# Optimization experiments

Hardware: AMD Instinct MI355X
Metric: run time of the kernel (lower is better)

## Reference

```python
"""Two layers of a hybrid decoder trunk with parallel gated token mixers.

Input  x: (BATCH, SEQ, D_MODEL) float32. Output: (BATCH, SEQ, D_MODEL).
Sixteen learned meta tokens are prepended. They sit at the end of a leading
partial block of length BLOCK, so the real tokens keep their block
boundaries. The meta tokens are dropped from the output. Each layer:
  h = RMSNorm_pre(x)
  one combined input projection -> [attn q,k,v,gate | ret q,k,v,gate |
                                    conv B,C,x,gate | 3 merge gates]
  A: sliding-window GQA (window 128) with per-head sinks + shared T5 bias
  B: multi-scale retention, chunkwise recurrent form
  C: short gated conv  B * conv3(C * x_in)
  each branch times SiLU(gate), projected to D_MODEL (stacked projection),
  merged by per-channel sigmoid gates, then one output projection
  x = x + RMSNorm_post(merged)
"""
import math
import jax, jax.numpy as jnp
from jax import lax
import numpy as np

D_MODEL = 1024
BATCH = 16
SEQ = 2048
DEPTH = 2

N_META = 16
BLOCK = 128
PAD_FRONT = BLOCK - N_META

ATT_HEADS = 8
ATT_KV_HEADS = 2
ATT_HEAD_DIM = 64
ATT_WIDTH = ATT_HEADS * ATT_HEAD_DIM
ATT_KV_WIDTH = ATT_KV_HEADS * ATT_HEAD_DIM
WINDOW = 128
N_BUCKETS = 32
MAX_EXACT = N_BUCKETS // 2
MAX_DISTANCE = 128

RET_HEADS = 4
RET_HEAD_DIM = 128
RET_WIDTH = RET_HEADS * RET_HEAD_DIM
ROT_BASE = 10000.0

CONV_WIDTH = 512
CONV_K = 3

N_BRANCH = 3
BRANCH_WIDTH = 512
SPLITS = (ATT_WIDTH, ATT_KV_WIDTH, ATT_KV_WIDTH, ATT_WIDTH,
          RET_WIDTH, RET_WIDTH, RET_WIDTH, RET_WIDTH,
          CONV_WIDTH, CONV_WIDTH, CONV_WIDTH, CONV_WIDTH,
          N_BRANCH * D_MODEL)
PROJ_WIDTH = 8448
RMS_EPS = 1e-6
GN_EPS = 1e-6
NEG_INF = -1e30


def _split_points():
    return [int(v) for v in np.cumsum(SPLITS)[:-1]]


def rms_norm(x, g):
    xf = x.astype(jnp.float32)
    y = xf * lax.rsqrt(jnp.mean(xf * xf, axis=-1, keepdims=True) + RMS_EPS)
    return (y * g.astype(jnp.float32)).astype(x.dtype)


def t5_causal_bucket(dist):
    n = jnp.maximum(dist, 0)
    nf = jnp.maximum(n, 1).astype(jnp.float32)
    large = MAX_EXACT + (jnp.log(nf / MAX_EXACT) / math.log(MAX_DISTANCE / MAX_EXACT)
                         * (N_BUCKETS - MAX_EXACT)).astype(jnp.int32)
    large = jnp.minimum(large, N_BUCKETS - 1)
    return jnp.where(n < MAX_EXACT, n, large)


def sliding_window_attention(q, k, v, sinks, rel_bias, valid):
    B, Lp = q.shape[0], q.shape[1]
    nc = Lp // BLOCK
    G = ATT_HEADS // ATT_KV_HEADS
    qb = q.reshape(B, nc, BLOCK, ATT_KV_HEADS, G, ATT_HEAD_DIM)

    def band(t):
        tb = t.reshape((B, nc, BLOCK) + t.shape[2:])
        prev = jnp.concatenate([jnp.zeros_like(tb[:, :1]), tb[:, :-1]], axis=1)
        return jnp.concatenate([prev, tb], axis=2)

    kb, vb = band(k), band(v)
    vblk = valid.reshape(nc, BLOCK)
    vprev = jnp.concatenate([jnp.zeros_like(vblk[:1]), vblk[:-1]], axis=0)
    valid_band = jnp.concatenate([vprev, vblk], axis=1)

    r = jnp.arange(BLOCK)[:, None]
    c = jnp.arange(2 * BLOCK)[None, :]
    dist = BLOCK + r - c
    in_window = (dist >= 0) & (dist < WINDOW)
    bias = rel_bias[t5_causal_bucket(dist)]
    bias = bias.reshape(BLOCK, 2 * BLOCK, ATT_KV_HEADS, G).transpose(2, 3, 0, 1).astype(jnp.float32)
    mask = in_window[None] & valid_band[:, None, :]

    s = jnp.einsum('bnqhgd,bnkhd->bnhgqk', qb, kb).astype(jnp.float32) * (ATT_HEAD_DIM ** -0.5) + bias
    s = jnp.where(mask[None, :, None, None], s, NEG_INF)
    sink = sinks.astype(jnp.float32).reshape(ATT_KV_HEADS, G)[None, None, :, :, None, None]
    m = jnp.maximum(jnp.max(s, axis=-1, keepdims=True), sink)
    p = jnp.exp(s - m)
    denom = jnp.sum(p, axis=-1, keepdims=True) + jnp.exp(sink - m)
    p = (p / denom).astype(v.dtype)
    o = jnp.einsum('bnhgqk,bnkhd->bnqhgd', p, vb)
    return o.reshape(B, Lp, ATT_WIDTH)


def rotate(t, pos):
    half = t.shape[-1] // 2
    theta = 1.0 / (ROT_BASE ** jnp.linspace(0.0, 1.0, half, dtype=jnp.float32))
    ang = pos.astype(jnp.float32)[:, None] * theta[None, :]
    cos = jnp.cos(ang)[None, :, None, :]
    sin = jnp.sin(ang)[None, :, None, :]
    t1, t2 = t[..., :half].astype(jnp.float32), t[..., half:].astype(jnp.float32)
    return jnp.concatenate([t1 * cos - t2 * sin, t1 * sin + t2 * cos], axis=-1).astype(t.dtype)


def retention(q, k, v, valid, pos):
    B, Lp = q.shape[0], q.shape[1]
    nc = Lp // BLOCK
    q = rotate(q, pos)
    k = rotate(k, pos) * (RET_HEAD_DIM ** -0.5)
    k = k * valid[None, :, None, None].astype(k.dtype)
    log_gamma = jnp.log1p(-(2.0 ** (-5.0 - jnp.arange(RET_HEADS, dtype=jnp.float32))))
    i = jnp.arange(BLOCK, dtype=jnp.float32)
    diff = i[:, None] - i[None, :]
    decay = jnp.where(diff[None] >= 0, jnp.exp(diff[None] * log_gamma[:, None, None]), 0.0)
    zeta = jnp.exp((BLOCK - 1 - i)[None, :] * log_gamma[:, None])
    xi = jnp.exp((i + 1)[None, :] * log_gamma[:, None])
    gamma_chunk = jnp.exp(BLOCK * log_gamma)[None, :, None, None]

    shp = (B, nc, BLOCK, RET_HEADS, RET_HEAD_DIM)
    qc, kc, vc = q.reshape(shp), k.reshape(shp), v.reshape(shp)
    inner_s = jnp.einsum('bnihd,bnjhd->bnhij', qc, kc) * decay
    inner = jnp.einsum('bnhij,bnjhe->bnihe', inner_s, vc)
    chunk_kv = jnp.einsum('bnjhd,bnjhe,hj->nbhde', kc, vc, zeta)

    def step(state, kv):
        return gamma_chunk * state + kv, state

    _, prev_states = lax.scan(step, jnp.zeros_like(chunk_kv[0]), chunk_kv)
    cross = jnp.einsum('bnihd,nbhde,hi->bnihe', qc, prev_states, xi)
    o = (inner + cross).astype(jnp.float32)
    mu = jnp.mean(o, axis=-1, keepdims=True)
    var = jnp.mean(jnp.square(o - mu), axis=-1, keepdims=True)
    o = (o - mu) * lax.rsqrt(var + GN_EPS)
    return o.reshape(B, Lp, RET_WIDTH).astype(q.dtype)


def short_conv_mixer(b_gate, c_gate, x_in, conv_w, valid):
    u = c_gate * x_in * valid[None, :, None].astype(x_in.dtype)
    y = lax.conv_general_dilated(u, conv_w[:, None, :].astype(u.dtype), window_strides=(1,),
                                 padding=[(CONV_K - 1, 0)],
                                 dimension_numbers=('NWC', 'WIO', 'NWC'),
                                 feature_group_count=CONV_WIDTH)
    return b_gate * y


def hybrid_layer(x, valid, pos, rel_bias, g_pre, w_in, conv_w, sinks, w_branch, w_out, g_post):
    B, Lp, _ = x.shape
    h = rms_norm(x, g_pre)
    proj = h @ w_in
    (aq, ak, av, ag, rq, rk, rv, rg, cb, cc, cx, cg, merge) = jnp.split(proj, _split_points(), axis=-1)

    ya = sliding_window_attention(aq.reshape(B, Lp, ATT_HEADS, ATT_HEAD_DIM),
                                  ak.reshape(B, Lp, ATT_KV_HEADS, ATT_HEAD_DIM),
                                  av.reshape(B, Lp, ATT_KV_HEADS, ATT_HEAD_DIM),
                                  sinks, rel_bias, valid) * jax.nn.silu(ag)
    yr = retention(rq.reshape(B, Lp, RET_HEADS, RET_HEAD_DIM),
                   rk.reshape(B, Lp, RET_HEADS, RET_HEAD_DIM),
                   rv.reshape(B, Lp, RET_HEADS, RET_HEAD_DIM), valid, pos) * jax.nn.silu(rg)
    yc = short_conv_mixer(cb, cc, cx, conv_w, valid) * jax.nn.silu(cg)

    branches = jnp.stack([ya, yr, yc], axis=2)
    branch_out = jnp.einsum('blgc,gcd->blgd', branches, w_branch)
    gates = jax.nn.sigmoid(merge.reshape(B, Lp, N_BRANCH, D_MODEL))
    mixed = jnp.sum(gates * branch_out, axis=2) @ w_out
    return x + rms_norm(mixed, g_post).astype(x.dtype)


def setup_inputs(seed: int = 0) -> dict:
    key = jax.random.key(seed)
    ks = jax.random.split(key, 10)
    f32 = jnp.float32
    x = jax.random.normal(ks[0], (BATCH, SEQ, D_MODEL), f32)
    meta_tokens = jax.random.normal(ks[1], (N_META, D_MODEL), f32)
    rel_bias = 0.1 * jax.random.normal(ks[2], (N_BUCKETS, ATT_HEADS), f32)
    norm_pre = 1.0 + 0.01 * jax.random.normal(ks[3], (DEPTH, D_MODEL), f32)
    w_in = jax.random.normal(ks[4], (DEPTH, D_MODEL, PROJ_WIDTH), f32) * (D_MODEL ** -0.5)
    conv_w = jax.random.normal(ks[5], (DEPTH, CONV_K, CONV_WIDTH), f32) * (CONV_K ** -0.5)
    attn_sinks = 0.5 * jax.random.normal(ks[6], (DEPTH, ATT_HEADS), f32)
    w_branch = jax.random.normal(ks[7], (DEPTH, N_BRANCH, BRANCH_WIDTH, D_MODEL), f32) * (BRANCH_WIDTH ** -0.5)
    w_out = jax.random.normal(ks[8], (DEPTH, D_MODEL, D_MODEL), f32) * (D_MODEL ** -0.5)
    norm_post = 1.0 + 0.01 * jax.random.normal(ks[9], (DEPTH, D_MODEL), f32)
    return {"x": x, "meta_tokens": meta_tokens, "rel_bias": rel_bias, "norm_pre": norm_pre,
            "w_in": w_in, "conv_w": conv_w, "attn_sinks": attn_sinks, "w_branch": w_branch,
            "w_out": w_out, "norm_post": norm_post}


def reference(x, meta_tokens, rel_bias, norm_pre, w_in, conv_w, attn_sinks, w_branch, w_out, norm_post):
    B, S, _ = x.shape
    pad = jnp.zeros((B, PAD_FRONT, D_MODEL), x.dtype)
    meta = jnp.broadcast_to(meta_tokens[None].astype(x.dtype), (B, N_META, D_MODEL))
    h = jnp.concatenate([pad, meta, x], axis=1)
    idx = jnp.arange(PAD_FRONT + N_META + S)
    valid = idx >= PAD_FRONT
    pos = idx - PAD_FRONT
    for l in range(DEPTH):
        h = hybrid_layer(h, valid, pos, rel_bias, norm_pre[l], w_in[l], conv_w[l],
                         attn_sinks[l], w_branch[l], w_out[l], norm_post[l])
    return h[:, PAD_FRONT + N_META:]
```

## Files before the change

### kernel.hip

```cpp
#include <hip/hip_runtime.h>
#include <cstdio>
#include <cstdint>
#include <cmath>
namespace pg8 {
#define PG8_LAS __attribute__((address_space(3)))
typedef unsigned short bf16_t;
typedef short bf16x8 __attribute__((ext_vector_type(8)));
typedef float f32x4 __attribute__((ext_vector_type(4)));
typedef unsigned u32x4 __attribute__((ext_vector_type(4)));
constexpr int BM = 256, BK = 64, HALF = 128, HTB = HALF * BK * 2  , STAGE_BYTES = 8 * HTB, NXCD = 8, WGM = 8;

__host__ __device__ __forceinline__ int lds_byte(int r, int c) { const int st = (r >> 4) * 2 + (c >> 5), rr = r & 15, cc = c & 31, ob = rr * 64 + cc * 2; return st * 1024 + (ob ^ (((ob >> 9) & 1) << 5)); }
__host__ __device__ __forceinline__ void stage_rc(int b, int& R, int& C) { const int st = b / 1024, sb = b % 1024, swz = sb ^ (((sb >> 9) & 1) << 5); R = (st >> 1) * 16 + swz / 64; C = (st & 1) * 32 + (swz % 64) / 2; }
__host__ __device__ __forceinline__ int perm32(int rho) { const int n = rho >> 4, i = rho & 15; return 8 * (i >> 2) + 4 * n + (i & 3); }

struct Unit { int pm, pn; };
struct Gemm { const bf16_t* A; const bf16_t* Bt; int M, N, K; };

struct StaticOrder {
    int nM, nN, nwg, G, c;
    __host__ __device__ void init(int M, int N, int G_, int c_) { nM = M / BM; nN = N / BM; nwg = nM * nN; G = G_; c = c_; }
    __host__ __device__ bool next(int i, Unit& u) const {
        const long L = (long)i * G + c; if (L >= nwg) return false;
        int wgid = (int)L; { const int q = nwg / NXCD, r = nwg % NXCD, xcd = wgid % NXCD, off = wgid / NXCD; wgid = (xcd < r ? xcd * (q + 1) : r * (q + 1) + (xcd - r) * q) + off; }
        const int nig = WGM * nN, gid = wgid / nig, fm = gid * WGM, gsz = (nM - fm) < WGM ? (nM - fm) : WGM;
        u.pm = fm + ((wgid % nig) % gsz); u.pn = (wgid % nig) / gsz; return true;
    }
    __device__ __forceinline__ void a_ready(const Unit&) const {}
    __device__ __forceinline__ void done(const Unit&) const {}
};


typedef __bf16 bf16x2n __attribute__((ext_vector_type(2))); typedef float f32x2n __attribute__((ext_vector_type(2)));
__device__ __forceinline__ unsigned cvt_pk_bf16(float lo, float hi) { const f32x2n v = {lo, hi}; return __builtin_bit_cast(unsigned, __builtin_convertvector(v, bf16x2n)); }
__device__ __forceinline__ float bflo(unsigned w) { return __uint_as_float(w << 16); }
__device__ __forceinline__ float bfhi(unsigned w) { return __uint_as_float(w & 0xffff0000u); }

struct EpiF32 {
    static constexpr bool PERM = false, AFTER_DRAIN = false, MID = false;
    float* C; int ldc;
    __device__ __forceinline__ void operator()(const f32x4 (&acc)[2][2][4][2], const Unit& u, int wr, int wc, int fr, int fq) const {
        const int row0 = u.pm * BM + wr * 64 + fr, col0 = u.pn * BM + wc * 32 + 4 * fq;
#pragma unroll
        for (int ai = 0; ai < 2; ++ai)
#pragma unroll
            for (int m = 0; m < 4; ++m) { float* rowp = C + (size_t)(row0 + ai * HALF + m * 16) * ldc + col0;
#pragma unroll
                for (int bj = 0; bj < 2; ++bj)
#pragma unroll
                    for (int n = 0; n < 2; ++n) *(f32x4*)(rowp + bj * HALF + n * 16) = acc[ai][bj][m][n]; }
    }
};
struct EpiBf16 {
    static constexpr bool PERM = true, AFTER_DRAIN = false, MID = false;
    bf16_t* O; int ldc;
    __device__ __forceinline__ void operator()(const f32x4 (&acc)[2][2][4][2], const Unit& u, int wr, int wc, int fr, int fq) const {
        const int row0 = u.pm * BM + wr * 64 + fr; const int col0 = u.pn * BM + wc * 32 + 8 * fq;
#pragma unroll
        for (int ai = 0; ai < 2; ++ai)
#pragma unroll
            for (int m = 0; m < 4; ++m) { bf16_t* rowp = O + (size_t)(row0 + ai * HALF + m * 16) * ldc + col0;
#pragma unroll
                for (int bj = 0; bj < 2; ++bj) { const f32x4 v0 = acc[ai][bj][m][0], v1 = acc[ai][bj][m][1];
                    u32x4 w; w.x = cvt_pk_bf16(v0[0], v0[1]); w.y = cvt_pk_bf16(v0[2], v0[3]); w.z = cvt_pk_bf16(v1[0], v1[1]); w.w = cvt_pk_bf16(v1[2], v1[3]);
                    *(u32x4*)(rowp + bj * HALF) = w; } }
    }
};
struct EpiGate {
    static constexpr bool PERM = true, AFTER_DRAIN = false, MID = true;
    static constexpr int LDG = 8448;
    bf16_t* O; int ldc; const bf16_t* G;
    __device__ __forceinline__ void scale(f32x4 (&acc)[2][2][4][2], const Unit& u, int which, int wr, int wc, int fr, int fq) const {
        unsigned off0 = ((unsigned)(u.pm * BM + wr * 64 + fr) * (unsigned)LDG + (unsigned)(u.pn * BM + wc * 32 + 8 * fq)) * 2u;
        asm volatile("" : "+v"(off0));
        const char* gb = (const char*)G + (size_t)((which == 3 ? 2 : which - 1) * 1024) * 2;
#pragma unroll
        for (int ai = 0; ai < 2; ++ai)
#pragma unroll
            for (int m = 0; m < 4; ++m) {
#pragma unroll
                for (int bj = 0; bj < 2; ++bj) {
                    const unsigned off = off0 + (unsigned)((ai * HALF + m * 16) * LDG * 2 + bj * HALF * 2);
                    const u32x4 wa = *(const u32x4*)(gb + off);
                    const u32x4 wb = *(const u32x4*)(gb + off + 2048);
                    float a[8] = {bflo(wa.x), bfhi(wa.x), bflo(wa.y), bfhi(wa.y), bflo(wa.z), bfhi(wa.z), bflo(wa.w), bfhi(wa.w)};
                    float b[8] = {bflo(wb.x), bfhi(wb.x), bflo(wb.y), bfhi(wb.y), bflo(wb.z), bfhi(wb.z), bflo(wb.w), bfhi(wb.w)};
                    float f[8];
#pragma unroll
                    for (int e = 0; e < 8; ++e) {
                        const float ea = __expf(-a[e]);
                        if (which == 3) f[e] = __builtin_amdgcn_rcpf(1.0f + ea);
                        else { const float eb = __expf(-b[e]); f[e] = (1.0f + eb) * __builtin_amdgcn_rcpf(1.0f + ea); }
                    }
                    f32x4 v0 = acc[ai][bj][m][0], v1 = acc[ai][bj][m][1];
                    v0[0] *= f[0]; v0[1] *= f[1]; v0[2] *= f[2]; v0[3] *= f[3]; v1[0] *= f[4]; v1[1] *= f[5]; v1[2] *= f[6]; v1[3] *= f[7];
                    acc[ai][bj][m][0] = v0; acc[ai][bj][m][1] = v1; }
                asm volatile("" ::: "memory"); }
    }
    __device__ __forceinline__ void mid(f32x4 (&acc)[2][2][4][2], const Unit& u, int which, int wr, int wc, int fr, int fq) const { scale(acc, u, which, wr, wc, fr, fq); }
    __device__ __forceinline__ void operator()(f32x4 (&acc)[2][2][4][2], const Unit& u, int wr, int wc, int fr, int fq) const {
        scale(acc, u, 3, wr, wc, fr, fq);
        const int row0 = u.pm * BM + wr * 64 + fr; const int col0 = u.pn * BM + wc * 32 + 8 * fq;
#pragma unroll
        for (int ai = 0; ai < 2; ++ai)
#pragma unroll
            for (int m = 0; m < 4; ++m) { bf16_t* rowp = O + (size_t)(row0 + ai * HALF + m * 16) * ldc + col0;
#pragma unroll
                for (int bj = 0; bj < 2; ++bj) { const f32x4 v0 = acc[ai][bj][m][0], v1 = acc[ai][bj][m][1];
                    u32x4 w; w.x = cvt_pk_bf16(v0[0], v0[1]); w.y = cvt_pk_bf16(v0[2], v0[3]); w.z = cvt_pk_bf16(v1[0], v1[1]); w.w = cvt_pk_bf16(v1[2], v1[3]);
                    *(u32x4*)(rowp + bj * HALF) = w; } }
    }
};
template <class Epi, class Sched, bool ALIGN_EPI = false, bool SP2 = false>
__device__ __forceinline__ void gemm_phase(PG8_LAS unsigned char* lds, const Gemm g, const Sched& S, const Epi& E, const int tid) {
    const int wid = __builtin_amdgcn_readfirstlane(tid >> 6), lane = tid & 63, wr = wid >> 2, wc = wid & 3, fr = lane & 15, fq = lane >> 4;
    const int K = g.K, nt = K / BK;
    unsigned voffA[2], voffB[2];
#pragma unroll
    for (int i = 0; i < 2; ++i) { int R, C; stage_rc(tid * 16 + i * 8192, R, C); const int Rb = Epi::PERM ? ((R & ~31) + perm32(R & 31)) : R;
        voffA[i] = (unsigned)(R * K + C) * 2u; voffB[i] = (unsigned)(Rb * K + C) * 2u; }
    const size_t kstep = (size_t)(BK * 2);
    const size_t hstep = (size_t)HALF * K * 2;
    const size_t tstep = 2 * hstep;
    const unsigned ldsw = (unsigned)wid * 1024u;
    const int aoff = lds_byte(wr * 64 + fr, fq * 8), boff = lds_byte(wc * 32 + fr, fq * 8);
#define PG8_SA(b, h) (((b) * 2 + (h)) * HTB)
#define PG8_SB(b, h) ((4 + (b) * 2 + (h)) * HTB)
#define PG8_STAGE(bufoff, gbase, voff) do { _Pragma("unroll") for (int _i = 0; _i < 2; ++_i) \
        __builtin_amdgcn_global_load_lds((const unsigned*)((const char*)(gbase) + (voff)[_i]), (PG8_LAS unsigned*)(lds + (bufoff) + ldsw + _i * 8192), 16, 0, 0); } while (0)
#define PG8_LDA(dst, b, h) do { _Pragma("unroll") for (int m = 0; m < 4; ++m) _Pragma("unroll") for (int k = 0; k < 2; ++k) dst[m][k] = *(const PG8_LAS bf16x8*)(lds + PG8_SA(b, h) + aoff + m * 2048 + k * 1024); } while (0)
#define PG8_LDB(dst, b, h) do { _Pragma("unroll") for (int n = 0; n < 2; ++n) _Pragma("unroll") for (int k = 0; k < 2; ++k) dst[n][k] = *(const PG8_LAS bf16x8*)(lds + PG8_SB(b, h) + boff + n * 2048 + k * 1024); } while (0)
#define PG8_MMA(ai, bj, At, Bt) do { __builtin_amdgcn_s_setprio(1); _Pragma("unroll") for (int m = 0; m < 4; ++m) _Pragma("unroll") for (int n = 0; n < 2; ++n) _Pragma("unroll") for (int k = 0; k < 2; ++k) \
        acc[ai][bj][m][n] = __builtin_amdgcn_mfma_f32_16x16x32_bf16(Bt[n][k], At[m][k], acc[ai][bj][m][n], 0, 0, 0); __builtin_amdgcn_s_setprio(0); } while (0)
#define PG8_WAIT_V(n) asm volatile("s_waitcnt vmcnt(" #n ")" ::: "memory")
#define PG8_WAIT_L(n) asm volatile("s_waitcnt lgkmcnt(" #n ")" ::: "memory")
#define PG8_BAR __builtin_amdgcn_s_barrier()
#define PG8_SCHED __builtin_amdgcn_sched_barrier(0)
    Unit cur, nxt; int ui = 0;
    if (!S.next(0, cur)) return;
    f32x4 acc[2][2][4][2];
#pragma unroll
    for (int a = 0; a < 2; ++a)
#pragma unroll
        for (int b = 0; b < 2; ++b)
#pragma unroll
            for (int m = 0; m < 4; ++m)
#pragma unroll
                for (int n = 0; n < 2; ++n) acc[a][b][m][n] = (f32x4){0.f, 0.f, 0.f, 0.f};
    bf16x8 At[4][2], B0[2][2], B1[2][2];
    const char* cA = (const char*)g.A + (size_t)cur.pm * tstep; const char* cB = (const char*)g.Bt + (size_t)cur.pn * tstep;
    S.a_ready(cur);
    if constexpr (SP2) {
        PG8_STAGE(PG8_SB(0, 0), cB, voffB); PG8_STAGE(PG8_SB(0, 1), cB + hstep, voffB); PG8_STAGE(PG8_SA(0, 0), cA, voffA); PG8_STAGE(PG8_SA(0, 1), cA + hstep, voffA);
        if (wr == 1) PG8_BAR;
        PG8_WAIT_V(2); PG8_BAR;
        PG8_STAGE(PG8_SB(1, 0), cB + kstep, voffB); PG8_STAGE(PG8_SA(1, 0), cA + kstep, voffA); PG8_STAGE(PG8_SB(1, 1), cB + hstep + kstep, voffB);
        PG8_WAIT_V(6); PG8_BAR;
    } else {
        PG8_STAGE(PG8_SB(0, 0), cB, voffB); PG8_STAGE(PG8_SA(0, 0), cA, voffA); PG8_STAGE(PG8_SB(0, 1), cB + hstep, voffB); PG8_STAGE(PG8_SA(0, 1), cA + hstep, voffA);
        if (wr == 1) PG8_BAR;
        PG8_WAIT_V(4); PG8_BAR;
        PG8_STAGE(PG8_SB(1, 0), cB + kstep, voffB); PG8_STAGE(PG8_SA(1, 0), cA + kstep, voffA); PG8_STAGE(PG8_SB(1, 1), cB + hstep + kstep, voffB);
        PG8_WAIT_V(6); PG8_BAR;
    }
    for (;;) {
        const bool has_next = S.next(ui + 1, nxt);
        const char* nA = has_next ? (const char*)g.A + (size_t)nxt.pm * tstep : cA; const char* nB = has_next ? (const char*)g.Bt + (size_t)nxt.pn * tstep : cB;
        const int seg = Epi::MID ? 8 : nt;
        for (int t0 = 0; t0 < nt; t0 += seg) {
        for (int t = t0; t < t0 + seg; t += 2) {
            const bool last = (t == nt - 2);
            const char* a1 = cA + (size_t)(t + 1) * kstep;
            const char* a2 = last ? nA : cA + (size_t)(t + 2) * kstep; const char* b2 = last ? nB : cB + (size_t)(t + 2) * kstep;
            const char* a3 = a2 + kstep; const char* b3 = b2 + kstep;
            if (last && has_next) S.a_ready(nxt);
            if constexpr (SP2) {
            PG8_LDB(B0, 0, 0); PG8_LDB(B1, 0, 1); PG8_SCHED; PG8_LDA(At, 0, 0); PG8_STAGE(PG8_SA(1, 1), a1 + hstep, voffA);
            PG8_WAIT_V(8); PG8_WAIT_L(0); PG8_BAR; PG8_MMA(0, 0, At, B0); PG8_MMA(0, 1, At, B1); PG8_BAR; PG8_SCHED;
            PG8_LDA(At, 0, 1); PG8_STAGE(PG8_SB(0, 0), b2, voffB); PG8_STAGE(PG8_SB(0, 1), b2 + hstep, voffB); PG8_STAGE(PG8_SA(0, 0), a2, voffA);
            PG8_WAIT_V(8); PG8_WAIT_L(0); PG8_BAR; PG8_MMA(1, 0, At, B0); PG8_MMA(1, 1, At, B1); PG8_BAR; PG8_SCHED;
            PG8_LDB(B0, 1, 0); PG8_LDB(B1, 1, 1); PG8_SCHED; PG8_LDA(At, 1, 0); PG8_STAGE(PG8_SA(0, 1), a2 + hstep, voffA);
            PG8_WAIT_V(8); PG8_WAIT_L(0); PG8_BAR; PG8_MMA(0, 0, At, B0); PG8_MMA(0, 1, At, B1); PG8_BAR; PG8_SCHED;
            PG8_LDA(At, 1, 1); PG8_STAGE(PG8_SB(1, 0), b3, voffB); PG8_STAGE(PG8_SB(1, 1), b3 + hstep, voffB); PG8_STAGE(PG8_SA(1, 0), a3, voffA);
            PG8_WAIT_V(8); PG8_WAIT_L(0); PG8_BAR; PG8_MMA(1, 0, At, B0); PG8_MMA(1, 1, At, B1); PG8_BAR; PG8_SCHED;
            } else {
            PG8_LDB(B0, 0, 0); PG8_SCHED; PG8_LDA(At, 0, 0); PG8_STAGE(PG8_SA(1, 1), a1 + hstep, voffA);
            PG8_WAIT_L(8); PG8_BAR; PG8_WAIT_L(0); PG8_MMA(0, 0, At, B0); PG8_BAR; PG8_SCHED;
            PG8_LDB(B1, 0, 1); PG8_STAGE(PG8_SB(0, 0), b2, voffB);
            PG8_BAR; PG8_WAIT_L(0); PG8_MMA(0, 1, At, B1); PG8_BAR;
            PG8_LDA(At, 0, 1); PG8_STAGE(PG8_SA(0, 0), a2, voffA);
            PG8_BAR; PG8_WAIT_L(0); PG8_MMA(1, 0, At, B0); PG8_BAR; PG8_SCHED;
            PG8_STAGE(PG8_SB(0, 1), b2 + hstep, voffB);
            PG8_WAIT_V(6); PG8_BAR; PG8_MMA(1, 1, At, B1); PG8_BAR;
            PG8_LDB(B0, 1, 0); PG8_SCHED; PG8_LDA(At, 1, 0); PG8_STAGE(PG8_SA(0, 1), a2 + hstep, voffA);
            PG8_WAIT_L(8); PG8_BAR; PG8_WAIT_L(0); PG8_MMA(0, 0, At, B0); PG8_BAR; PG8_SCHED;
            PG8_LDB(B1, 1, 1); PG8_STAGE(PG8_SB(1, 0), b3, voffB);
            PG8_BAR; PG8_WAIT_L(0); PG8_MMA(0, 1, At, B1); PG8_BAR;
            PG8_LDA(At, 1, 1); PG8_STAGE(PG8_SA(1, 0), a3, voffA);
            PG8_BAR; PG8_WAIT_L(0); PG8_MMA(1, 0, At, B0); PG8_BAR; PG8_SCHED;
            PG8_STAGE(PG8_SB(1, 1), b3 + hstep, voffB);
            PG8_WAIT_V(6); PG8_BAR; PG8_MMA(1, 1, At, B1); PG8_BAR;
            }
        }
        if constexpr (Epi::MID) { if (t0 + seg < nt) E.mid(acc, cur, t0 / seg + 1, wr, wc, fr, fq); }
        }
        if constexpr (ALIGN_EPI) { if (wr == 0) PG8_BAR; }
        if constexpr (!Epi::AFTER_DRAIN) { E(acc, cur, wr, wc, fr, fq); S.done(cur); }
        if (!has_next) break;
#pragma unroll
        for (int a = 0; a < 2; ++a)
#pragma unroll
            for (int b = 0; b < 2; ++b)
#pragma unroll
                for (int m = 0; m < 4; ++m)
#pragma unroll
                    for (int n = 0; n < 2; ++n) acc[a][b][m][n] = (f32x4){0.f, 0.f, 0.f, 0.f};
        cur = nxt; cA = nA; cB = nB; ++ui;
        if constexpr (ALIGN_EPI) { if (wr == 1) PG8_BAR; }
    }
    PG8_WAIT_V(0);
    if constexpr (!ALIGN_EPI) { if (wr == 0) PG8_BAR; }
    PG8_BAR;
    if constexpr (Epi::AFTER_DRAIN) { E.fused(acc, cur, wr, wc, fr, fq, lds, wid, lane); S.done(cur); }
#undef PG8_SA
#undef PG8_SB
#undef PG8_STAGE
#undef PG8_LDA
#undef PG8_LDB
#undef PG8_MMA
#undef PG8_WAIT_V
#undef PG8_WAIT_L
#undef PG8_BAR
#undef PG8_SCHED
}
}


constexpr int NWAVES = 8, NTHR = 512;
constexpr int D = 1024, BATCH = 16, SEQ = 2048, BLK = 128, NMETA = 16, PADF = 112, LP = 2176;
constexpr int PW = 8448;
constexpr int HB = 8, MH = HB * SEQ, NCB = SEQ / BLK;
constexpr int C_AQ = 0, C_AK = 512, C_AV = 640, C_AG = 768, C_RQ = 1280, C_RK = 1792, C_RV = 2304, C_RG = 2816, C_CB = 3328, C_CC = 3840, C_CX = 4352, C_CG = 4864, C_MG = 5376;
constexpr int BRW = 1536;
constexpr float RMS_EPS = 1e-6f, GN_EPS = 1e-6f;
constexpr int NPH = 6, NSTEPS = 1 + 4 * NPH;

constexpr size_t MiB = 1u << 20;
constexpr size_t WS_CTL = 0, CTL_ZERO_BYTES = 1 * MiB;
constexpr size_t WS_WIN = 1 * MiB, WIN_BYTES = (size_t)PW * D * 2;
constexpr size_t WS_WBR = 34 * MiB, WBR_BYTES = (size_t)D * BRW * 2;
constexpr size_t WS_WOUT = 40 * MiB, WOUT_BYTES = (size_t)D * D * 2;
constexpr size_t WS_ROT = 44 * MiB;
constexpr size_t WS_XN = 46 * MiB;
constexpr size_t WS_BR = 78 * MiB;
constexpr size_t WS_H = 126 * MiB;
constexpr size_t WS_PROJ = 190 * MiB;
constexpr size_t WS_KV = 454 * MiB;
constexpr size_t WS_PROJM = 470 * MiB;
constexpr size_t WS_BRM = 473 * MiB;
constexpr size_t WS_MIXM = 474 * MiB, WS_YM = WS_MIXM + 64 * 1024, WS_XNM = WS_YM + 64 * 1024, WS_KVM = WS_XNM + 64 * 1024;
constexpr size_t WS_END = 476 * MiB;
static_assert(WS_WIN + 2 * WIN_BYTES <= WS_WBR && WS_WBR + 2 * WBR_BYTES <= WS_WOUT && WS_WOUT + 2 * WOUT_BYTES <= WS_ROT && WS_ROT + (size_t)LP * 64 * 8 <= WS_XN, "ws map 1");
static_assert(WS_XN + (size_t)MH * D * 2 <= WS_BR && WS_BR + (size_t)MH * BRW * 2 <= WS_H && WS_H + (size_t)MH * D * 4 <= WS_PROJ && WS_PROJ + (size_t)MH * PW * 2 <= WS_KV && WS_KV + (size_t)HB * 4 * NCB * 32768 <= WS_PROJM, "ws map 2");
static_assert(WS_PROJM + (size_t)128 * PW * 2 <= WS_BRM && WS_BRM + (size_t)128 * BRW * 2 <= WS_MIXM && WS_KVM + 4 * 32768 <= WS_END, "ws map 3");
constexpr int CW_TMO = 0, CW_CODE = 1, CW_BAR = 4096;

constexpr int RING_OFF = 0, RING_BYTES = 131072;
constexpr int LDS_BYTES = 147456;
constexpr int LDSCTL_OFF = LDS_BYTES - 1024, MISC_OFF = LDSCTL_OFF + 320;

#define GAS __attribute__((address_space(1)))
#define LAS __attribute__((address_space(3)))
typedef unsigned short bf16;
typedef unsigned v4u __attribute__((ext_vector_type(4)));
typedef unsigned v2u __attribute__((ext_vector_type(2)));
typedef float f32x4 __attribute__((ext_vector_type(4)));
typedef GAS unsigned gu32;
#define RLX_AGENT __ATOMIC_RELAXED, __HIP_MEMORY_SCOPE_AGENT
#define LDS_WAIT() asm volatile("s_waitcnt lgkmcnt(0)" ::: "memory")
#define VM_WAIT() asm volatile("s_waitcnt vmcnt(0)" ::: "memory")
__device__ __forceinline__ unsigned f2bf(float f) { unsigned u = __builtin_bit_cast(unsigned, f); return (u + 0x7fffu + ((u >> 16) & 1u)) >> 16; }
__device__ __forceinline__ unsigned pk2(float lo, float hi) { return f2bf(lo) | (f2bf(hi) << 16); }
__device__ __forceinline__ float bf2f(bf16 h) { return __uint_as_float((unsigned)h << 16); }
__device__ __forceinline__ float bflo(unsigned w) { return __uint_as_float(w << 16); }
__device__ __forceinline__ float bfhi(unsigned w) { return __uint_as_float(w & 0xffff0000u); }
__device__ __forceinline__ v4u zero4() { unsigned z = 0u; asm volatile("" : "+v"(z)); return (v4u){z, z, z, z}; }
__device__ __forceinline__ float silu(float g) { return g / (1.0f + __expf(-g)); }
__device__ __forceinline__ float wave_sum(float v) {
#pragma unroll
    for (int o = 1; o < 64; o <<= 1) v += __shfl_xor(v, o);
    return v;
}
__device__ __forceinline__ int t5_bucket(int n) {
    return n < 16 ? n : 16 + (n >= 19) + (n >= 21) + (n >= 24) + (n >= 27) + (n >= 31) + (n >= 35) + (n >= 40) + (n >= 46) + (n >= 52) + (n >= 59) + (n >= 67) + (n >= 77) + (n >= 87) + (n >= 99) + (n >= 113);
}

#define XB_TMO      128
#define XB_XCNT(j)  (256  + 64 * (j))
#define XB_XSUB(j)  (1280 + 64 * (j))
#define XB_XGEN(j)  (2304 + 64 * (j))
#define XB_TOP      3328
#define XB_TOPGEN   3392
#define XCD_BAR_WORDS 3456
#define XB_SPIN_CAP (1u << 18)

__device__ __forceinline__ unsigned xb_ld(unsigned* p)              { return __hip_atomic_load(p, __ATOMIC_RELAXED, __HIP_MEMORY_SCOPE_AGENT); }
__device__ __forceinline__ unsigned xb_add(unsigned* p, unsigned v) { return __hip_atomic_fetch_add(p, v, __ATOMIC_RELAXED, __HIP_MEMORY_SCOPE_AGENT); }
__device__ __forceinline__ unsigned xb_xcc_id() { return (unsigned)__builtin_amdgcn_s_getreg((3 << 11) | 20) & 0xFu; }
#define XB_SPIN(cond, bar) do { unsigned _sp = 0; while (cond) { __builtin_amdgcn_s_sleep(1); \
    if ((++_sp & 255u) == 0u) { if (xb_ld(&(bar)[XB_TMO])) break; if (_sp > XB_SPIN_CAP) { atomicAdd(&(bar)[XB_TMO], 1u); break; } } } } while (0)

struct XcdBarrier {
    unsigned* bar; unsigned x;
    volatile LAS unsigned* st;
};

__device__ __forceinline__ XcdBarrier xcd_barrier_post(unsigned* bar, volatile LAS unsigned* st) {
    XcdBarrier b; b.bar = bar; b.x = xb_xcc_id(); b.st = st;
    if (threadIdx.x == 0) (void)xb_add(&bar[XB_XCNT(b.x)], 1u);
    return b;
}
__device__ __forceinline__ void xcd_barrier_complete(unsigned* bar, unsigned x, unsigned& nloc, unsigned& nx) {
    const unsigned G = gridDim.x * gridDim.y * gridDim.z;
    unsigned sum, cnt, mine, sp = 0u;
    for (;;) {
        sum = 0u; cnt = 0u; mine = 0u;
#pragma unroll
        for (unsigned j = 0; j < 16; ++j) { const unsigned c = xb_ld(&bar[XB_XCNT(j)]); sum += c; cnt += (c > 0u) ? 1u : 0u; mine = (j == x) ? c : mine; }
        if (sum == G) break;
        __builtin_amdgcn_s_sleep(1);
        if ((++sp & 255u) == 0u) { if (xb_ld(&bar[XB_TMO])) break; if (sp > XB_SPIN_CAP) { atomicAdd(&bar[XB_TMO], 1u); break; } }
    }
    nloc = mine > 0u ? mine : 1u; nx = cnt > 0u ? cnt : 1u;
}

__device__ __forceinline__ void xcd_barrier(const XcdBarrier& b) {
    asm volatile("s_waitcnt vmcnt(0)" ::: "memory");
    __syncthreads();
    if (threadIdx.x == 0) {
        unsigned* bar = b.bar;
        __builtin_amdgcn_s_waitcnt(0);
        unsigned nloc = b.st[0], nx = b.st[1];
        if (nloc == 0u) { xcd_barrier_complete(bar, b.x, nloc, nx); b.st[0] = nloc; b.st[1] = nx; }
        const unsigned old = xb_add(&bar[XB_XSUB(b.x)], 1u);
        const unsigned gen = old / nloc;
        if (old + 1u == (gen + 1u) * nloc) {
            __builtin_amdgcn_fence(__ATOMIC_RELEASE, "agent");
            asm volatile("s_waitcnt vmcnt(0)" ::: "memory");
            const unsigned og = xb_add(&bar[XB_TOP], 1u);
            const unsigned tg = og / nx;
            if (og + 1u == (tg + 1u) * nx) xb_add(&bar[XB_TOPGEN], 1u);
            else XB_SPIN(xb_ld(&bar[XB_TOPGEN]) == tg, bar);
            __builtin_amdgcn_fence(__ATOMIC_ACQUIRE, "agent");
            xb_add(&bar[XB_XGEN(b.x)], 1u);
            asm volatile("s_waitcnt vmcnt(0)" ::: "memory");
        } else {
            XB_SPIN(xb_ld(&bar[XB_XGEN(b.x)]) == gen, bar);
            __builtin_amdgcn_fence(__ATOMIC_ACQUIRE, "agent");
            asm volatile("s_waitcnt vmcnt(0)" ::: "memory");
        }
    }
    __syncthreads();
}


struct Args { const float* in[10]; float* out; unsigned char* ws; int ph_lo, ph_hi; };

__device__ __forceinline__ void p0_transpose_item(const float* W, int K, int N, bf16* WT, int ldt, int koff, LAS float* scr, int item, int lane) {
    const int nblk = N / 32, kb = item / nblk, nb = item % nblk, k0 = 64 * kb, n0 = 32 * nb;
#pragma unroll 8
    for (int i = 0; i < 32; ++i) { const int kk = 2 * i + (lane >> 5); scr[kk * 33 + (lane & 31)] = W[(size_t)(k0 + kk) * N + n0 + (lane & 31)]; }
    LDS_WAIT(); asm volatile("" ::: "memory");
    const int c = lane & 7;
#pragma unroll
    for (int j = 0; j < 4; ++j) { const int n = (lane >> 3) + 8 * j; const LAS float* s = scr + (8 * c) * 33 + n;
        v4u o; o.x = pk2(s[0 * 33], s[1 * 33]); o.y = pk2(s[2 * 33], s[3 * 33]); o.z = pk2(s[4 * 33], s[5 * 33]); o.w = pk2(s[6 * 33], s[7 * 33]);
        *(GAS v4u*)(WT + (size_t)(n0 + n) * ldt + koff + k0 + 8 * c) = o; }
    LDS_WAIT(); asm volatile("" ::: "memory");
}

__device__ __forceinline__ void rms_row_to_bf16(const f32x4 (&v)[4], const float* g, bf16* orow, int lane) {
    float s2 = 0.f;
#pragma unroll
    for (int j = 0; j < 4; ++j) s2 += (v[j].x * v[j].x + v[j].y * v[j].y) + (v[j].z * v[j].z + v[j].w * v[j].w);
    const float rstd = 1.0f / sqrtf(wave_sum(s2) * (1.f / D) + RMS_EPS);
    GAS v2u* o8 = (GAS v2u*)orow + lane;
#pragma unroll
    for (int j = 0; j < 4; ++j) { const f32x4 gg = ((const f32x4*)g)[lane + 64 * j]; v2u w; w.x = pk2(v[j].x * rstd * gg.x, v[j].y * rstd * gg.y); w.y = pk2(v[j].z * rstd * gg.z, v[j].w * rstd * gg.w); o8[64 * j] = w; }
}
__device__ __forceinline__ void xn_from_input(const Args& a, int half, int gw, int NGW, int lane) {
    bf16* XN = (bf16*)(a.ws + WS_XN);
    for (int r = gw; r < MH + NMETA; r += NGW) {
        const float* src = r < MH ? a.in[0] + ((size_t)half * MH + r) * D : a.in[1] + (size_t)(r - MH) * D;
        bf16* orow = r < MH ? XN + (size_t)r * D : (bf16*)(a.ws + WS_XNM) + (size_t)(r - MH) * D;
        f32x4 v[4];
#pragma unroll
        for (int j = 0; j < 4; ++j) v[j] = ((const f32x4*)src)[lane + 64 * j];
        rms_row_to_bf16(v, a.in[3], orow, lane);
    }
}

__device__ __forceinline__ void p0_prologue(const Args& a, LAS unsigned char* lds, int tid, int wave, int lane) {
    LAS float* scr = (LAS float*)(lds + RING_OFF + wave * 16384);
    const int gw = blockIdx.x * NWAVES + wave, NGW = gridDim.x * NWAVES;
    constexpr int I_IN = (D / 64) * (PW / 32), I_BR = (512 / 64) * (D / 32), I_OUT = (D / 64) * (D / 32);
    constexpr int PER_LAYER = I_IN + 3 * I_BR + I_OUT, NITEMS = 2 * PER_LAYER;
    for (int it = gw; it < NITEMS; it += NGW) {
        const int l = it / PER_LAYER; int r = it - l * PER_LAYER;
        if (r < I_IN) { p0_transpose_item(a.in[4] + (size_t)l * D * PW, D, PW, (bf16*)(a.ws + WS_WIN + l * WIN_BYTES), D, 0, scr, r, lane); continue; } r -= I_IN;
        if (r < 3 * I_BR) { const int g = r / I_BR; p0_transpose_item(a.in[7] + ((size_t)l * 3 + g) * 512 * D, 512, D, (bf16*)(a.ws + WS_WBR + l * WBR_BYTES), BRW, g * 512, scr, r - g * I_BR, lane); continue; } r -= 3 * I_BR;
        p0_transpose_item(a.in[8] + (size_t)l * D * D, D, D, (bf16*)(a.ws + WS_WOUT + l * WOUT_BYTES), D, 0, scr, r, lane);
    }
    float* rc = (float*)(a.ws + WS_ROT); float* rs = rc + LP * 64;
    for (int e = (blockIdx.x * NTHR + tid); e < LP * 64; e += gridDim.x * NTHR) {
        const int idx = e >> 6, i = e & 63;
        const float lin = (float)i / 63.0f;
        const float theta = (float)(1.0 / pow(10000.0, (double)lin));
        const float ang = (float)(idx - PADF) * theta;
        rc[e] = (float)cos((double)ang); rs[e] = (float)sin((double)ang);
    }
    { v4u* pz = (v4u*)(a.ws + WS_PROJM); const v4u z4 = zero4(); for (int i = blockIdx.x * NTHR + tid; i < PADF * PW * 2 / 16; i += gridDim.x * NTHR) pz[i] = z4; }
    xn_from_input(a, 0, gw, NGW, lane);
}

__device__ __forceinline__ void p5_norm_residual(const Args& a, int half, int layer, int gw, int NGW, int lane) {
    const float* Y = (const float*)(a.ws + WS_PROJ); float* H = (float*)(a.ws + WS_H); bf16* XN = (bf16*)(a.ws + WS_XN);
    const float* gpost = a.in[9] + layer * D;
    const int nrows = layer == 0 ? MH + NMETA : MH;
    for (int r = gw; r < nrows; r += NGW) {
        const bool meta = r >= MH;
        const float* ysrc = meta ? (const float*)(a.ws + WS_YM) + (size_t)(r - MH) * D : Y + (size_t)r * D;
        const float* hsrc = meta ? a.in[1] + (size_t)(r - MH) * D : (layer == 0 ? a.in[0] + ((size_t)half * MH + r) * D : H + (size_t)r * D);
        f32x4 y[4], h[4]; float s2 = 0.f;
#pragma unroll
        for (int j = 0; j < 4; ++j) { y[j] = ((const f32x4*)ysrc)[lane + 64 * j]; h[j] = ((const f32x4*)hsrc)[lane + 64 * j]; s2 += (y[j].x * y[j].x + y[j].y * y[j].y) + (y[j].z * y[j].z + y[j].w * y[j].w); }
        const float rstd = 1.0f / sqrtf(wave_sum(s2) * (1.f / D) + RMS_EPS);
#pragma unroll
        for (int j = 0; j < 4; ++j) { const f32x4 gg = ((const f32x4*)gpost)[lane + 64 * j];
            h[j].x += y[j].x * rstd * gg.x; h[j].y += y[j].y * rstd * gg.y; h[j].z += y[j].z * rstd * gg.z; h[j].w += y[j].w * rstd * gg.w; }
        if (layer == 0) {
            if (!meta) {
#pragma unroll
                for (int j = 0; j < 4; ++j) ((f32x4*)(H + (size_t)r * D))[lane + 64 * j] = h[j];
            }
            rms_row_to_bf16(h, a.in[3] + D, meta ? (bf16*)(a.ws + WS_XNM) + (size_t)(r - MH) * D : XN + (size_t)r * D, lane);
        } else {
            float* orow = a.out + ((size_t)half * MH + r) * D;
#pragma unroll
            for (int j = 0; j < 4; ++j) ((f32x4*)orow)[lane + 64 * j] = h[j];
        }
    }
}

typedef short bf16x8m __attribute__((ext_vector_type(8)));
#define MFMA16(a, b, c) __builtin_amdgcn_mfma_f32_16x16x32_bf16((a), (b), (c), 0, 0, 0)
__device__ __forceinline__ f32x4 small16_dot(const bf16* A, int lda, const bf16* Bt, int ldb, int K, int lane) {
    const bf16* ap = A + (size_t)(lane & 15) * lda + 8 * (lane >> 4); const bf16* bp = Bt + (size_t)(lane & 15) * ldb + 8 * (lane >> 4);
    f32x4 acc = (f32x4){0.f, 0.f, 0.f, 0.f};
    for (int ks = 0; ks < K / 32; ++ks) acc = MFMA16(*(const bf16x8m*)(ap + 32 * ks), *(const bf16x8m*)(bp + 32 * ks), acc);
    return acc;
}
__device__ __forceinline__ void meta_inproj_task(const Args& a, int layer, int nt, int lane) {
    const f32x4 acc = small16_dot((const bf16*)(a.ws + WS_XNM), D, (const bf16*)(a.ws + WS_WIN + layer * WIN_BYTES) + (size_t)(16 * nt) * D, D, D, lane);
    bf16* o = (bf16*)(a.ws + WS_PROJM) + (size_t)(PADF + 4 * (lane >> 4)) * PW + 16 * nt + (lane & 15);
#pragma unroll
    for (int r = 0; r < 4; ++r) o[(size_t)r * PW] = (bf16)f2bf(acc[r]);
}
__device__ __forceinline__ void meta_branch_task(const Args& a, int layer, int nt, int lane) {
    const bf16* PM = (const bf16*)(a.ws + WS_PROJM) + (size_t)PADF * PW; const bf16* BM = (const bf16*)(a.ws + WS_BRM) + (size_t)PADF * BRW;
    const bf16* W = (const bf16*)(a.ws + WS_WBR + layer * WBR_BYTES) + (size_t)(16 * nt) * BRW;
    float o[4] = {0.f, 0.f, 0.f, 0.f};
#pragma unroll
    for (int g = 0; g < 3; ++g) {
        const f32x4 acc = small16_dot(BM + g * 512, BRW, W + g * 512, BRW, 512, lane);
#pragma unroll
        for (int r = 0; r < 4; ++r) { const float mg = bf2f(PM[(size_t)(4 * (lane >> 4) + r) * PW + C_MG + g * 1024 + 16 * nt + (lane & 15)]); o[r] += acc[r] / (1.0f + __expf(-mg)); }
    }
    bf16* op = (bf16*)(a.ws + WS_MIXM) + (size_t)(4 * (lane >> 4)) * D + 16 * nt + (lane & 15);
#pragma unroll
    for (int r = 0; r < 4; ++r) op[(size_t)r * D] = (bf16)f2bf(o[r]);
}
__device__ __forceinline__ void meta_out_task(const Args& a, int layer, int nt, int lane) {
    const f32x4 acc = small16_dot((const bf16*)(a.ws + WS_MIXM), D, (const bf16*)(a.ws + WS_WOUT + layer * WOUT_BYTES) + (size_t)(16 * nt) * D, D, D, lane);
    float* o = (float*)(a.ws + WS_YM) + (size_t)(4 * (lane >> 4)) * D + 16 * nt + (lane & 15);
#pragma unroll
    for (int r = 0; r < 4; ++r) o[(size_t)r * D] = acc[r];
}

struct Chunk { const bf16* cur; const bf16* prev; bf16* br; int cur_from, prev_from, idx0; };
__device__ __forceinline__ Chunk make_chunk(unsigned char* ws, int bl, int c) {
    Chunk k;
    const bf16* PROJ = (const bf16*)(ws + WS_PROJ); const bf16* PM = (const bf16*)(ws + WS_PROJM);
    if (c < 0) { k.cur = PM; k.prev = nullptr; k.br = (bf16*)(ws + WS_BRM); k.cur_from = PADF; k.prev_from = BLK; k.idx0 = 0; }
    else { const size_t r0 = (size_t)bl * SEQ + (size_t)c * BLK; k.cur = PROJ + r0 * PW; k.prev = c > 0 ? k.cur - (size_t)BLK * PW : PM; k.br = (bf16*)(ws + WS_BR) + r0 * BRW; k.cur_from = 0; k.prev_from = c > 0 ? 0 : PADF; k.idx0 = BLK + c * BLK; }
    return k;
}
typedef float f32x16 __attribute__((ext_vector_type(16)));
typedef short bf16x8 __attribute__((ext_vector_type(8)));
#define MFMA32(a, b, c) __builtin_amdgcn_mfma_f32_32x32x16_bf16((a), (b), (c), 0, 0, 0)
__device__ __forceinline__ unsigned cvtpk(float lo, float hi) { return pg8::cvt_pk_bf16(lo, hi); }
__device__ __forceinline__ bf16x8 pack8(float a0, float a1, float a2, float a3, float a4, float a5, float a6, float a7) {
    v4u w; w.x = cvtpk(a0, a1); w.y = cvtpk(a2, a3); w.z = cvtpk(a4, a5); w.w = cvtpk(a6, a7); return __builtin_bit_cast(bf16x8, w);
}
__device__ __forceinline__ bf16x8 join2(v2u lo, v2u hi) { v4u w; w.x = lo.x; w.y = lo.y; w.z = hi.x; w.w = hi.y; return __builtin_bit_cast(bf16x8, w); }

constexpr int AT_KP = 144, AT_VP = 520;
constexpr int AT_K_OFF = 0, AT_VT_OFF = 256 * AT_KP, AT_BIAS_OFF = AT_VT_OFF + 64 * AT_VP, AT_END = AT_BIAS_OFF + 4 * 128 * 4;
__device__ __forceinline__ void attn_unit(const Args& a, int layer, const Chunk ck, int hk, LAS unsigned char* lds, int tid) {
    asm volatile("" : "+v"(tid));
    const int lane = tid & 63, wave = __builtin_amdgcn_readfirstlane(tid >> 6);
#pragma unroll
    for (int k4 = 0; k4 < 4; ++k4) {
        const int it = tid + k4 * NTHR, c = it >> 3, ch = it & 7; v4u v = zero4();
        if (c >= BLK) v = *(const v4u*)(ck.cur + (size_t)(c - BLK) * PW + C_AK + hk * 64 + ch * 8);
        else if (ck.prev) v = *(const v4u*)(ck.prev + (size_t)c * PW + C_AK + hk * 64 + ch * 8);
        *(LAS v4u*)(lds + AT_K_OFF + c * AT_KP + ch * 16) = v;
    }
#pragma unroll
    for (int k2 = 0; k2 < 2; ++k2) {
        const int it = tid + k2 * NTHR, ch = it >> 7, i = it & 127, c0 = 2 * i; v4u v0 = zero4(), v1 = v0;
        if (c0 >= BLK || ck.prev) { const bf16* p = (c0 >= BLK ? ck.cur + (size_t)(c0 - BLK) * PW : ck.prev + (size_t)c0 * PW) + C_AV + hk * 64 + ch * 8; v0 = *(const v4u*)p; v1 = *(const v4u*)(p + PW); }
        const unsigned e0[4] = {v0.x, v0.y, v0.z, v0.w}, e1[4] = {v1.x, v1.y, v1.z, v1.w};
#pragma unroll
        for (int k = 0; k < 4; ++k) {
            const unsigned lo = (e0[k] & 0xffffu) | (e1[k] << 16), hi = (e0[k] >> 16) | (e1[k] & 0xffff0000u);
            *(LAS unsigned*)(lds + AT_VT_OFF + (ch * 8 + 2 * k) * AT_VP + c0 * 2) = lo;
            *(LAS unsigned*)(lds + AT_VT_OFF + (ch * 8 + 2 * k + 1) * AT_VP + c0 * 2) = hi;
        }
    }
    { const int g = tid >> 7, dist = tid & 127; ((LAS float*)(lds + AT_BIAS_OFF))[tid] = a.in[2][t5_bucket(dist) * 8 + hk * 4 + g]; }
    __syncthreads();
    const int g = wave & 3, qh = wave >> 2, hq = hk * 4 + g, q = lane & 31, h = lane >> 5;
    const float sink = a.in[6][layer * 8 + hq];
    const LAS float* biasd = (const LAS float*)(lds + AT_BIAS_OFF) + g * 128;
    for (int qb2 = 0; qb2 < 2; ++qb2) {
        const int r0 = 64 * qh + 32 * qb2;
        const bf16* qrow = ck.cur + (size_t)(r0 + q) * PW;
        bf16x8 qf[4];
#pragma unroll
        for (int ks = 0; ks < 4; ++ks) qf[ks] = *(const bf16x8*)(qrow + C_AQ + hq * 64 + 16 * ks + 8 * h);
        f32x16 sc[5];
#pragma unroll
        for (int t = 0; t < 5; ++t) {
            f32x16 acc;
#pragma unroll
            for (int i = 0; i < 16; ++i) acc[i] = 0.f;
#pragma unroll
            for (int ks = 0; ks < 4; ++ks) { const bf16x8 kf = *(const LAS bf16x8*)(lds + AT_K_OFF + (r0 + 32 * t + q) * AT_KP + (16 * ks + 8 * h) * 2); acc = MFMA32(kf, qf[ks], acc); }
            sc[t] = acc;
        }
        float mloc = -1e30f;
#pragma unroll
        for (int t = 0; t < 5; ++t)
#pragma unroll
            for (int reg = 0; reg < 16; ++reg) {
                const int kk = (reg & 3) + 8 * (reg >> 2) + 4 * h, dist = 128 + q - 32 * t - kk, c = r0 + 32 * t + kk;
                const bool ok = (dist >= 0) && (dist < 128) && (c >= BLK ? c - BLK >= ck.cur_from : c >= ck.prev_from);
                const float s = ok ? sc[t][reg] * 0.125f + biasd[dist & 127] : -1e30f;
                sc[t][reg] = s; mloc = fmaxf(mloc, s);
            }
        const float m = fmaxf(fmaxf(mloc, __shfl_xor(mloc, 32)), sink);
        float lloc = 0.f;
#pragma unroll
        for (int t = 0; t < 5; ++t)
#pragma unroll
            for (int reg = 0; reg < 16; ++reg) { const float p = __expf(sc[t][reg] - m); sc[t][reg] = p; lloc += p; }
        const float inv = 1.0f / (lloc + __shfl_xor(lloc, 32) + __expf(sink - m));
        f32x16 o[2];
#pragma unroll
        for (int db = 0; db < 2; ++db)
#pragma unroll
            for (int i = 0; i < 16; ++i) o[db][i] = 0.f;
#pragma unroll
        for (int t = 0; t < 5; ++t)
#pragma unroll
            for (int s2 = 0; s2 < 2; ++s2) {
                const bf16x8 pf = pack8(sc[t][8 * s2 + 0], sc[t][8 * s2 + 1], sc[t][8 * s2 + 2], sc[t][8 * s2 + 3], sc[t][8 * s2 + 4], sc[t][8 * s2 + 5], sc[t][8 * s2 + 6], sc[t][8 * s2 + 7]);
                const int keyb = r0 + 32 * t + 16 * s2 + 4 * h;
#pragma unroll
                for (int db = 0; db < 2; ++db) {
                    const LAS unsigned char* vp = lds + AT_VT_OFF + (32 * db + q) * AT_VP + keyb * 2;
                    const bf16x8 vf = join2(*(const LAS v2u*)vp, *(const LAS v2u*)(vp + 16));
                    o[db] = MFMA32(vf, pf, o[db]);
                }
            }
        const bf16* grp = qrow + C_AG + hq * 64; bf16* orp = ck.br + (size_t)(r0 + q) * BRW + hq * 64;
#pragma unroll
        for (int db = 0; db < 2; ++db)
#pragma unroll
            for (int g4 = 0; g4 < 4; ++g4) {
                const int d0 = 32 * db + 8 * g4 + 4 * h;
                const v2u gw = *(const v2u*)(grp + d0);
                v2u w; w.x = cvtpk(o[db][4 * g4 + 0] * inv * silu(bflo(gw.x)), o[db][4 * g4 + 1] * inv * silu(bfhi(gw.x)));
                w.y = cvtpk(o[db][4 * g4 + 2] * inv * silu(bflo(gw.y)), o[db][4 * g4 + 3] * inv * silu(bfhi(gw.y)));
                *(v2u*)(orp + d0) = w;
            }
    }
    __syncthreads();
}

constexpr int CV_RUN = 8;
__device__ __forceinline__ void conv_item(const Args& a, int layer, const bf16* cur, const bf16* p1, const bf16* p2, bf16* out, int lane) {
    asm volatile("" : "+v"(lane));
    const float* cw = a.in[5] + layer * 3 * 512 + lane * 8;
    float w0[8], w1[8], w2[8];
#pragma unroll
    for (int e = 0; e < 8; ++e) { w0[e] = cw[e]; w1[e] = cw[512 + e]; w2[e] = cw[1024 + e]; }
    float u1[8], u2[8];
#pragma unroll
    for (int k = 2; k >= 1; --k) {
        const bf16* p = (k == 2 ? p2 : p1) + lane * 8;
        const v4u c = *(const v4u*)(p + C_CC), x = *(const v4u*)(p + C_CX);
        const unsigned cc[4] = {c.x, c.y, c.z, c.w}, xx[4] = {x.x, x.y, x.z, x.w};
#pragma unroll
        for (int e = 0; e < 4; ++e) { const float ua = bflo(cc[e]) * bflo(xx[e]), ub = bfhi(cc[e]) * bfhi(xx[e]); if (k == 2) { u2[2 * e] = ua; u2[2 * e + 1] = ub; } else { u1[2 * e] = ua; u1[2 * e + 1] = ub; } }
    }
    for (int k = 0; k < CV_RUN; ++k) {
        const bf16* p = cur + (size_t)k * PW + lane * 8;
        const v4u c = *(const v4u*)(p + C_CC), x = *(const v4u*)(p + C_CX), b = *(const v4u*)(p + C_CB), gt = *(const v4u*)(p + C_CG);
        const unsigned cc[4] = {c.x, c.y, c.z, c.w}, xx[4] = {x.x, x.y, x.z, x.w}, bb[4] = {b.x, b.y, b.z, b.w}, gg[4] = {gt.x, gt.y, gt.z, gt.w};
        unsigned ow[4];
#pragma unroll
        for (int e = 0; e < 4; ++e) {
            const float ua = bflo(cc[e]) * bflo(xx[e]), ub = bfhi(cc[e]) * bfhi(xx[e]);
            const float ya = w2[2 * e] * ua + w1[2 * e] * u1[2 * e] + w0[2 * e] * u2[2 * e], yb = w2[2 * e + 1] * ub + w1[2 * e + 1] * u1[2 * e + 1] + w0[2 * e + 1] * u2[2 * e + 1];
            u2[2 * e] = u1[2 * e]; u2[2 * e + 1] = u1[2 * e + 1]; u1[2 * e] = ua; u1[2 * e + 1] = ub;
            ow[e] = cvtpk(bflo(bb[e]) * ya * silu(bflo(gg[e])), bfhi(bb[e]) * yb * silu(bfhi(gg[e])));
        }
        *(v4u*)(out + (size_t)k * BRW + 1024 + lane * 8) = (v4u){ow[0], ow[1], ow[2], ow[3]};
    }
}
__device__ __forceinline__ void conv_run(const Args& a, int layer, int item, int lane) {
    const bf16* PROJ = (const bf16*)(a.ws + WS_PROJ); const bf16* PM = (const bf16*)(a.ws + WS_PROJM);
    if (item < MH / CV_RUN) {
        const size_t r = (size_t)item * CV_RUN; const bf16* cur = PROJ + r * PW;
        const bool first = (item % (SEQ / CV_RUN)) == 0;
        conv_item(a, layer, cur, first ? PM + (size_t)127 * PW : cur - PW, first ? PM + (size_t)126 * PW : cur - 2 * (size_t)PW, (bf16*)(a.ws + WS_BR) + r * BRW, lane);
    } else {
        const int r = PADF + (item - MH / CV_RUN) * CV_RUN; const bf16* cur = PM + (size_t)r * PW;
        conv_item(a, layer, cur, cur - PW, cur - 2 * (size_t)PW, (bf16*)(a.ws + WS_BRM) + (size_t)r * BRW, lane);
    }
}
constexpr int RT_P = 272;
constexpr int RT_KP = 0, RT_VT = 128 * RT_P, RT_KZT = 2 * 128 * RT_P, RT_ST = 2 * 128 * RT_P, RT_STAT = 3 * 128 * RT_P, RT_END = RT_STAT + 2 * 128 * 8;
constexpr int KV_IMG = 128 * 128;

template <bool W_KP, bool W_KZT>
__device__ __forceinline__ void ret_stage_k(const bf16* cur, int cidx0, const float* rc, const float* rs, LAS unsigned char* lds, int hd, float l2g, int wave, int lane) {
    const int c = wave, jp = lane, j0 = 2 * jp;
    const bf16* p = cur + (size_t)j0 * PW + C_RK + hd * 128 + c * 8;
    const v4u a0 = *(const v4u*)p, a1 = *(const v4u*)(p + 64), b0 = *(const v4u*)(p + PW), b1 = *(const v4u*)(p + PW + 64);
    const int idx0 = cidx0 + j0;
    const f32x4 ca0 = *(const f32x4*)(rc + idx0 * 64 + c * 8), ca1 = *(const f32x4*)(rc + idx0 * 64 + c * 8 + 4), sa0 = *(const f32x4*)(rs + idx0 * 64 + c * 8), sa1 = *(const f32x4*)(rs + idx0 * 64 + c * 8 + 4);
    const f32x4 cb0 = *(const f32x4*)(rc + (idx0 + 1) * 64 + c * 8), cb1 = *(const f32x4*)(rc + (idx0 + 1) * 64 + c * 8 + 4), sb0 = *(const f32x4*)(rs + (idx0 + 1) * 64 + c * 8), sb1 = *(const f32x4*)(rs + (idx0 + 1) * 64 + c * 8 + 4);
    const unsigned A0[4] = {a0.x, a0.y, a0.z, a0.w}, A1[4] = {a1.x, a1.y, a1.z, a1.w}, B0[4] = {b0.x, b0.y, b0.z, b0.w}, B1[4] = {b1.x, b1.y, b1.z, b1.w};
    const float CA[8] = {ca0.x, ca0.y, ca0.z, ca0.w, ca1.x, ca1.y, ca1.z, ca1.w}, SA[8] = {sa0.x, sa0.y, sa0.z, sa0.w, sa1.x, sa1.y, sa1.z, sa1.w};
    const float CB[8] = {cb0.x, cb0.y, cb0.z, cb0.w, cb1.x, cb1.y, cb1.z, cb1.w}, SB[8] = {sb0.x, sb0.y, sb0.z, sb0.w, sb1.x, sb1.y, sb1.z, sb1.w};
    const float ksc = 0.08838834764831845f;
    float ra1[8], ra2[8], rb1[8], rb2[8];
#pragma unroll
    for (int e = 0; e < 8; ++e) {
        const float t1a = (e & 1) ? bfhi(A0[e >> 1]) : bflo(A0[e >> 1]), t2a = (e & 1) ? bfhi(A1[e >> 1]) : bflo(A1[e >> 1]);
        const float t1b = (e & 1) ? bfhi(B0[e >> 1]) : bflo(B0[e >> 1]), t2b = (e & 1) ? bfhi(B1[e >> 1]) : bflo(B1[e >> 1]);
        ra1[e] = (t1a * CA[e] - t2a * SA[e]) * ksc; ra2[e] = (t1a * SA[e] + t2a * CA[e]) * ksc;
        rb1[e] = (t1b * CB[e] - t2b * SB[e]) * ksc; rb2[e] = (t1b * SB[e] + t2b * CB[e]) * ksc;
    }
    if (W_KP) {
        v4u w;
        w.x = cvtpk(ra1[0], ra1[1]); w.y = cvtpk(ra1[2], ra1[3]); w.z = cvtpk(ra1[4], ra1[5]); w.w = cvtpk(ra1[6], ra1[7]); *(LAS v4u*)(lds + RT_KP + j0 * RT_P + (c * 8) * 2) = w;
        w.x = cvtpk(ra2[0], ra2[1]); w.y = cvtpk(ra2[2], ra2[3]); w.z = cvtpk(ra2[4], ra2[5]); w.w = cvtpk(ra2[6], ra2[7]); *(LAS v4u*)(lds + RT_KP + j0 * RT_P + (64 + c * 8) * 2) = w;
        w.x = cvtpk(rb1[0], rb1[1]); w.y = cvtpk(rb1[2], rb1[3]); w.z = cvtpk(rb1[4], rb1[5]); w.w = cvtpk(rb1[6], rb1[7]); *(LAS v4u*)(lds + RT_KP + (j0 + 1) * RT_P + (c * 8) * 2) = w;
        w.x = cvtpk(rb2[0], rb2[1]); w.y = cvtpk(rb2[2], rb2[3]); w.z = cvtpk(rb2[4], rb2[5]); w.w = cvtpk(rb2[6], rb2[7]); *(LAS v4u*)(lds + RT_KP + (j0 + 1) * RT_P + (64 + c * 8) * 2) = w;
    }
    if (W_KZT) {
        const float za = exp2f((float)(127 - j0) * l2g), zb = exp2f((float)(126 - j0) * l2g);
#pragma unroll
        for (int e = 0; e < 8; ++e) {
            *(LAS unsigned*)(lds + RT_KZT + (c * 8 + e) * RT_P + j0 * 2) = cvtpk(ra1[e] * za, rb1[e] * zb);
            *(LAS unsigned*)(lds + RT_KZT + (64 + c * 8 + e) * RT_P + j0 * 2) = cvtpk(ra2[e] * za, rb2[e] * zb);
        }
    }
}
__device__ __forceinline__ void ret_stage_vt(const bf16* cur, LAS unsigned char* lds, int hd, int wave, int lane) {
#pragma unroll
    for (int cc = 0; cc < 2; ++cc) {
        const int c = wave + 8 * cc, j0 = 2 * lane;
        const bf16* p = cur + (size_t)j0 * PW + C_RV + hd * 128 + c * 8;
        const v4u v0 = *(const v4u*)p, v1 = *(const v4u*)(p + PW);
        const unsigned e0[4] = {v0.x, v0.y, v0.z, v0.w}, e1[4] = {v1.x, v1.y, v1.z, v1.w};
#pragma unroll
        for (int k = 0; k < 4; ++k) {
            *(LAS unsigned*)(lds + RT_VT + (c * 8 + 2 * k) * RT_P + j0 * 2) = (e0[k] & 0xffffu) | (e1[k] << 16);
            *(LAS unsigned*)(lds + RT_VT + (c * 8 + 2 * k + 1) * RT_P + j0 * 2) = (e0[k] >> 16) | (e1[k] & 0xffff0000u);
        }
    }
}
__device__ __forceinline__ void ret_kv_unit(const Args& a, const Chunk ck, int hd, bf16* img, LAS unsigned char* lds, int tid) {
    asm volatile("" : "+v"(tid));
    const float* rc = (const float*)(a.ws + WS_ROT); const float* rs = rc + LP * 64;
    const int lane = tid & 63, wave = __builtin_amdgcn_readfirstlane(tid >> 6);
    const float l2g = log2f(1.0f - exp2f(-5.0f - (float)hd));
    const int it = wave & 3, eh = wave >> 2, q = lane & 31, h = lane >> 5;
    ret_stage_k<false, true>(ck.cur, ck.idx0, rc, rs, lds, hd, l2g, wave, lane);
    ret_stage_vt(ck.cur, lds, hd, wave, lane);
    __syncthreads();
#pragma unroll
    for (int eb = 0; eb < 2; ++eb) {
        const int et = 2 * eh + eb;
        f32x16 acc;
#pragma unroll
        for (int i = 0; i < 16; ++i) acc[i] = 0.f;
#pragma unroll
        for (int s8 = 0; s8 < 8; ++s8) {
            const bf16x8 kz = *(const LAS bf16x8*)(lds + RT_KZT + (32 * it + q) * RT_P + (16 * s8 + 8 * h) * 2);
            const bf16x8 vf = *(const LAS bf16x8*)(lds + RT_VT + (32 * et + q) * RT_P + (16 * s8 + 8 * h) * 2);
            acc = MFMA32(kz, vf, acc);
        }
        v4u w0, w1;
        w0.x = cvtpk(acc[0], acc[1]); w0.y = cvtpk(acc[2], acc[3]); w0.z = cvtpk(acc[4], acc[5]); w0.w = cvtpk(acc[6], acc[7]);
        w1.x = cvtpk(acc[8], acc[9]); w1.y = cvtpk(acc[10], acc[11]); w1.z = cvtpk(acc[12], acc[13]); w1.w = cvtpk(acc[14], acc[15]);
        v4u* op = (v4u*)(img + ((wave * 2 + eb) * 64 + lane) * 16);
        op[0] = w0; op[1] = w1;
    }
    __syncthreads();
}
__device__ __forceinline__ void ret_out_unit(const Args& a, const Chunk ck, int hd, const bf16* kv0, int nprev, const bf16* kvm, LAS unsigned char* lds, int tid) {
    asm volatile("" : "+v"(tid));
    const float* rc = (const float*)(a.ws + WS_ROT); const float* rs = rc + LP * 64;
    const int lane = tid & 63, wave = __builtin_amdgcn_readfirstlane(tid >> 6);
    const float l2g = log2f(1.0f - exp2f(-5.0f - (float)hd));
    const int it = wave & 3, eh = wave >> 2, q = lane & 31, h = lane >> 5;
    {
        f32x16 Sacc[2];
#pragma unroll
        for (int b = 0; b < 2; ++b)
#pragma unroll
            for (int i = 0; i < 16; ++i) Sacc[b][i] = 0.f;
        const int loff = (wave * 2 * 64 + lane) * 16;
        for (int m = (kvm ? -1 : 0); m < nprev; ++m) {
            const float w = exp2f(128.0f * (float)(nprev - 1 - m) * l2g);
            const v4u* ip = (const v4u*)((m < 0 ? kvm : kv0 + (size_t)m * KV_IMG) + loff);
            const v4u x0 = ip[0], x1 = ip[1], y0 = ip[64 * 2], y1 = ip[64 * 2 + 1];
            const unsigned X[8] = {x0.x, x0.y, x0.z, x0.w, x1.x, x1.y, x1.z, x1.w}, Y[8] = {y0.x, y0.y, y0.z, y0.w, y1.x, y1.y, y1.z, y1.w};
#pragma unroll
            for (int k = 0; k < 8; ++k) { Sacc[0][2 * k] += w * bflo(X[k]); Sacc[0][2 * k + 1] += w * bfhi(X[k]); Sacc[1][2 * k] += w * bflo(Y[k]); Sacc[1][2 * k + 1] += w * bfhi(Y[k]); }
        }
#pragma unroll
        for (int eb = 0; eb < 2; ++eb)
#pragma unroll
            for (int g4 = 0; g4 < 4; ++g4) {
                v2u w; w.x = cvtpk(Sacc[eb][4 * g4 + 0], Sacc[eb][4 * g4 + 1]); w.y = cvtpk(Sacc[eb][4 * g4 + 2], Sacc[eb][4 * g4 + 3]);
                *(LAS v2u*)(lds + RT_ST + (32 * (2 * eh + eb) + q) * RT_P + (32 * it + 8 * g4 + 4 * h) * 2) = w;
            }
    }
    ret_stage_k<true, false>(ck.cur, ck.idx0, rc, rs, lds, hd, l2g, wave, lane);
    ret_stage_vt(ck.cur, lds, hd, wave, lane);
    bf16x8 qf[8];
    {
        const int il = 32 * it + q, idx = ck.idx0 + il;
        const bf16* p = ck.cur + (size_t)il * PW + C_RQ + hd * 128;
#pragma unroll
        for (int ks = 0; ks < 4; ++ks) {
            const int d0 = 16 * ks + 8 * h;
            const v4u x1 = *(const v4u*)(p + d0), x2 = *(const v4u*)(p + 64 + d0);
            const f32x4 c0 = *(const f32x4*)(rc + idx * 64 + d0), c1 = *(const f32x4*)(rc + idx * 64 + d0 + 4), s0 = *(const f32x4*)(rs + idx * 64 + d0), s1 = *(const f32x4*)(rs + idx * 64 + d0 + 4);
            const unsigned X1[4] = {x1.x, x1.y, x1.z, x1.w}, X2[4] = {x2.x, x2.y, x2.z, x2.w};
            const float C[8] = {c0.x, c0.y, c0.z, c0.w, c1.x, c1.y, c1.z, c1.w}, S[8] = {s0.x, s0.y, s0.z, s0.w, s1.x, s1.y, s1.z, s1.w};
            float r1[8], r2[8];
#pragma unroll
            for (int e = 0; e < 8; ++e) { const float t1 = (e & 1) ? bfhi(X1[e >> 1]) : bflo(X1[e >> 1]), t2 = (e & 1) ? bfhi(X2[e >> 1]) : bflo(X2[e >> 1]); r1[e] = t1 * C[e] - t2 * S[e]; r2[e] = t1 * S[e] + t2 * C[e]; }
            qf[ks] = pack8(r1[0], r1[1], r1[2], r1[3], r1[4], r1[5], r1[6], r1[7]);
            qf[ks + 4] = pack8(r2[0], r2[1], r2[2], r2[3], r2[4], r2[5], r2[6], r2[7]);
        }
    }
    __syncthreads();
    bf16x8 tf[4][2];
#pragma unroll
    for (int jt = 0; jt < 4; ++jt) {
        if (jt <= it) {
            f32x16 acc;
#pragma unroll
            for (int i = 0; i < 16; ++i) acc[i] = 0.f;
#pragma unroll
            for (int ks = 0; ks < 8; ++ks) { const bf16x8 kf = *(const LAS bf16x8*)(lds + RT_KP + (32 * jt + q) * RT_P + (16 * ks + 8 * h) * 2); acc = MFMA32(kf, qf[ks], acc); }
#pragma unroll
            for (int reg = 0; reg < 16; ++reg) {
                const int diff = (32 * it + q) - (32 * jt + (reg & 3) + 8 * (reg >> 2) + 4 * h);
                acc[reg] = diff >= 0 ? acc[reg] * exp2f((float)diff * l2g) : 0.f;
            }
            tf[jt][0] = pack8(acc[0], acc[1], acc[2], acc[3], acc[4], acc[5], acc[6], acc[7]);
            tf[jt][1] = pack8(acc[8], acc[9], acc[10], acc[11], acc[12], acc[13], acc[14], acc[15]);
        }
    }
    const float xi = exp2f((float)(32 * it + q + 1) * l2g);
    f32x16 o[2];
#pragma unroll
    for (int eb = 0; eb < 2; ++eb) {
        const int et = 2 * eh + eb;
        f32x16 ain, ac;
#pragma unroll
        for (int i = 0; i < 16; ++i) { ain[i] = 0.f; ac[i] = 0.f; }
#pragma unroll
        for (int jt = 0; jt < 4; ++jt) {
            if (jt <= it) {
#pragma unroll
                for (int s2 = 0; s2 < 2; ++s2) {
                    const LAS unsigned char* vp = lds + RT_VT + (32 * et + q) * RT_P + (32 * jt + 16 * s2 + 4 * h) * 2;
                    ain = MFMA32(join2(*(const LAS v2u*)vp, *(const LAS v2u*)(vp + 16)), tf[jt][s2], ain);
                }
            }
        }
#pragma unroll
        for (int ks = 0; ks < 8; ++ks) { const bf16x8 sf = *(const LAS bf16x8*)(lds + RT_ST + (32 * et + q) * RT_P + (16 * ks + 8 * h) * 2); ac = MFMA32(sf, qf[ks], ac); }
#pragma unroll
        for (int i = 0; i < 16; ++i) o[eb][i] = ain[i] + xi * ac[i];
    }
    float sm = 0.f;
#pragma unroll
    for (int eb = 0; eb < 2; ++eb)
#pragma unroll
        for (int i = 0; i < 16; ++i) sm += o[eb][i];
    sm += __shfl_xor(sm, 32);
    const float mw = sm * (1.0f / 64.0f);
    float m2 = 0.f;
#pragma unroll
    for (int eb = 0; eb < 2; ++eb)
#pragma unroll
        for (int i = 0; i < 16; ++i) { const float dlt = o[eb][i] - mw; m2 += dlt * dlt; }
    m2 += __shfl_xor(m2, 32);
    if (h == 0) { LAS float* st = (LAS float*)(lds + RT_STAT) + (eh * 128 + 32 * it + q) * 2; st[0] = mw; st[1] = m2; }
    __syncthreads();
    {
        const LAS float* s0 = (const LAS float*)(lds + RT_STAT) + (0 * 128 + 32 * it + q) * 2; const LAS float* s1 = (const LAS float*)(lds + RT_STAT) + (1 * 128 + 32 * it + q) * 2;
        const float m0 = s0[0], q0 = s0[1], m1 = s1[0], q1 = s1[1];
        const float mean = 0.5f * (m0 + m1), dm = m0 - m1;
        const float var = (q0 + q1 + 32.0f * dm * dm) * (1.0f / 128.0f);
        const float rstd = 1.0f / sqrtf(var + GN_EPS);
        const bf16* grp = ck.cur + (size_t)(32 * it + q) * PW + C_RG + hd * 128; bf16* orp = ck.br + (size_t)(32 * it + q) * BRW + 512 + hd * 128;
#pragma unroll
        for (int eb = 0; eb < 2; ++eb)
#pragma unroll
            for (int g4 = 0; g4 < 4; ++g4) {
                const int e0 = 32 * (2 * eh + eb) + 8 * g4 + 4 * h;
                const v2u gw = *(const v2u*)(grp + e0);
                v2u w; w.x = cvtpk((o[eb][4 * g4 + 0] - mean) * rstd * silu(bflo(gw.x)), (o[eb][4 * g4 + 1] - mean) * rstd * silu(bfhi(gw.x)));
                w.y = cvtpk((o[eb][4 * g4 + 2] - mean) * rstd * silu(bflo(gw.y)), (o[eb][4 * g4 + 3] - mean) * rstd * silu(bfhi(gw.y)));
                *(v2u*)(orp + e0) = w;
            }
    }
    __syncthreads();
}
static_assert(AT_END <= LDSCTL_OFF && RT_END <= LDSCTL_OFF, "mixer LDS images fit below the control words");

#ifndef PROBE_RET
#define PROBE_RET 1
#endif
#ifndef PROBE_ATT
#define PROBE_ATT 1
#endif
#ifndef PROBE_CONV
#define PROBE_CONV 1
#endif
#ifndef PROBE_REP
#define PROBE_REP -1
#endif
#ifndef MK_PER_STEP
#define MK_PER_STEP 0
#endif
__device__ __forceinline__ void run_step(const Args& args, int s, LAS unsigned char* lds, int tid, int bid, int G) {
    const int lane = tid & 63, wave = __builtin_amdgcn_readfirstlane(tid >> 6);
    const int gw = bid * NWAVES + wave, NGW = G * NWAVES;
    if (s == 0) {
        p0_prologue(args, lds, tid, wave, lane);
    } else {
        const int q = s - 1, hl = q / NPH, ph = q - hl * NPH, half = hl >> 1, layer = hl & 1;
        bf16* KV = (bf16*)(args.ws + WS_KV); bf16* KVM = (bf16*)(args.ws + WS_KVM);
        if (ph == 0) {
            for (int nt = gw; nt < PW / 16; nt += NGW) meta_inproj_task(args, layer, nt, lane);
            pg8::Gemm g{(const pg8::bf16_t*)(args.ws + WS_XN), (const pg8::bf16_t*)(args.ws + WS_WIN + layer * WIN_BYTES), MH, PW, D};
            pg8::StaticOrder S; S.init(MH, PW, G, bid);
            pg8::EpiBf16 E{(pg8::bf16_t*)(args.ws + WS_PROJ), PW};
            pg8::gemm_phase<pg8::EpiBf16, pg8::StaticOrder, true, true>(lds + RING_OFF, g, S, E, tid);
        } else if (ph == 1) {
            const int NATT = HB * NCB * 2 + (layer == 0 ? 2 : 0), NKV = HB * 4 * NCB + 4, NCV = MH / CV_RUN + (layer == 0 ? 2 : 0);
            for (int rep = 0; rep < PROBE_ATT; ++rep) for (int u = bid; u < NATT; u += G) {
                if (u < HB * NCB * 2) attn_unit(args, layer, make_chunk(args.ws, u / (NCB * 2), (u % (NCB * 2)) >> 1), u & 1, lds, tid);
                else attn_unit(args, layer, make_chunk(args.ws, 0, -1), u & 1, lds, tid);
            }
            for (int rep = 0; rep < PROBE_RET; ++rep) for (int u = G - 1 - bid; u < NKV; u += G) {
                if (u < HB * 4 * NCB) { const int bh = u / NCB, c = u % NCB; ret_kv_unit(args, make_chunk(args.ws, bh >> 2, c), bh & 3, KV + (size_t)u * KV_IMG, lds, tid); }
                else { const int hd = u - HB * 4 * NCB; ret_kv_unit(args, make_chunk(args.ws, 0, -1), hd, KVM + (size_t)hd * KV_IMG, lds, tid); }
            }
            for (int rep = 0; rep < PROBE_CONV; ++rep) for (int it = gw; it < NCV; it += NGW) conv_run(args, layer, it, lane);
        } else if (ph == 2) {
            const int NOUT = HB * 4 * NCB + (layer == 0 ? 4 : 0);
            for (int rep = 0; rep < PROBE_RET; ++rep) for (int j = bid; j < NOUT; j += G) {
                if (j < HB * 4 * NCB) { const int c = NCB - 1 - j / (HB * 4), bh = j % (HB * 4); ret_out_unit(args, make_chunk(args.ws, bh >> 2, c), bh & 3, KV + (size_t)(bh * NCB) * KV_IMG, c, KVM + (size_t)(bh & 3) * KV_IMG, lds, tid); }
                else { const int hd = j - HB * 4 * NCB; ret_out_unit(args, make_chunk(args.ws, 0, -1), hd, KV, 0, nullptr, lds, tid); }
            }
        } else if (ph == 3) {
            if (layer == 0 && wave == 0 && bid < D / 16) meta_branch_task(args, layer, bid, lane);
            pg8::Gemm g{(const pg8::bf16_t*)(args.ws + WS_BR), (const pg8::bf16_t*)(args.ws + WS_WBR + layer * WBR_BYTES), MH, D, BRW};
            pg8::StaticOrder S; S.init(MH, D, G, bid);
            pg8::EpiGate E{(pg8::bf16_t*)(args.ws + WS_XN), D, (const pg8::bf16_t*)(args.ws + WS_PROJ) + C_MG};
            pg8::gemm_phase<pg8::EpiGate, pg8::StaticOrder, true, true>(lds + RING_OFF, g, S, E, tid);
        } else if (ph == 4) {
            if (layer == 0 && wave == 0 && bid < D / 16) meta_out_task(args, layer, bid, lane);
            pg8::Gemm g{(const pg8::bf16_t*)(args.ws + WS_XN), (const pg8::bf16_t*)(args.ws + WS_WOUT + layer * WOUT_BYTES), MH, D, D};
            pg8::StaticOrder S; S.init(MH, D, G, bid);
            pg8::EpiF32 E{(float*)(args.ws + WS_PROJ), D};
            pg8::gemm_phase<pg8::EpiF32, pg8::StaticOrder, true, true>(lds + RING_OFF, g, S, E, tid);
        } else {
            p5_norm_residual(args, half, layer, gw, NGW, lane);
            if (half == 0 && layer == 1) xn_from_input(args, 1, gw, NGW, lane);
        }
    }
}
typedef const __attribute__((address_space(4))) Args* KArgsPtr;
#if defined(__HIP_DEVICE_COMPILE__)
#define LOAD_ARGS(a) KArgsPtr a##_p = (KArgsPtr)__builtin_amdgcn_kernarg_segment_ptr(); asm volatile("" : "+s"(a##_p)); Args a; \
    _Pragma("unroll") for (int _i = 0; _i < 10; ++_i) a.in[_i] = a##_p->in[_i]; a.out = a##_p->out; a.ws = a##_p->ws; a.ph_lo = a##_p->ph_lo; a.ph_hi = a##_p->ph_hi
#else
#define LOAD_ARGS(a) const Args a = args
#endif

__global__ void __launch_bounds__(NTHR, 2) fwd_kernel(Args args) {
    extern __shared__ __attribute__((aligned(16))) unsigned char lds_raw[];
    LAS unsigned char* lds = (LAS unsigned char*)lds_raw;
    for (int u = threadIdx.x; u < (LDS_BYTES - LDSCTL_OFF) / 4; u += NTHR) ((LAS unsigned*)(lds + LDSCTL_OFF))[u] = 0u;
    __syncthreads();
    const int lo = args.ph_lo, hi = args.ph_hi;
#if MK_PER_STEP
    run_step(args, lo, lds, (int)threadIdx.x, (int)blockIdx.x, (int)gridDim.x);
#else
    (void)xcd_barrier_post((unsigned*)((gu32*)(args.ws + WS_CTL) + CW_BAR), (volatile LAS unsigned*)(lds + MISC_OFF) + 8);
#define GRID_BARRIER() do { LOAD_ARGS(b); XcdBarrier bar; bar.bar = (unsigned*)((gu32*)(b.ws + WS_CTL) + CW_BAR); bar.x = xb_xcc_id(); bar.st = (volatile LAS unsigned*)(lds + MISC_OFF) + 8; xcd_barrier(bar); } while (0)
    int s0 = lo;
    const int wave_s = __builtin_amdgcn_readfirstlane((int)threadIdx.x >> 6);
    if (s0 == 0) {
        { LOAD_ARGS(a); run_step(a, 0, lds, (int)threadIdx.x, (int)blockIdx.x, (int)gridDim.x); }
        if (hi > 1) GRID_BARRIER();
        s0 = 1;
    }
    for (int s = s0; s < hi; ++s) {
        LAS unsigned char* ldsq = lds; asm volatile("" : "+s"(ldsq));
        int bid = blockIdx.x, gsz = gridDim.x; asm volatile("" : "+s"(bid), "+s"(gsz));
        int tid; asm volatile("v_mbcnt_lo_u32_b32 %0, -1, 0\n\tv_mbcnt_hi_u32_b32 %0, -1, %0\n\tv_lshl_add_u32 %0, %1, 6, %0" : "=&v"(tid) : "s"(wave_s));
        int sq = s; asm volatile("" : "+s"(sq));
        if (sq == 0) continue;
        { LOAD_ARGS(a); run_step(a, sq, ldsq, tid, bid, gsz); }
#if PROBE_REP >= 0
        if ((sq - 1) % NPH == PROBE_REP) { GRID_BARRIER(); LOAD_ARGS(a); run_step(a, sq, ldsq, tid, bid, gsz); }
#endif
        if (s + 1 < hi) GRID_BARRIER();
    }
#endif
}

extern "C" void kernel_launch(void* const* d_in, const int* in_sizes, int n_in, void* d_out, int out_size, void* d_ws, size_t ws_size, hipStream_t stream) {
    static int grid = 0;
    if (grid == 0) {
        if (n_in != 10 || in_sizes[0] != BATCH * SEQ * D || out_size != BATCH * SEQ * D || ws_size < WS_END) { fprintf(stderr, "kernel_launch: unexpected shapes (n_in %d in0 %d out %d ws %zu)\n", n_in, n_in > 0 ? in_sizes[0] : -1, out_size, ws_size); grid = -1; return; }
        int dev = 0, cus = 0;
        if (hipGetDevice(&dev) != hipSuccess || hipDeviceGetAttribute(&cus, hipDeviceAttributeMultiprocessorCount, dev) != hipSuccess) { grid = -1; return; }
        if (hipFuncSetAttribute((const void*)fwd_kernel, hipFuncAttributeMaxDynamicSharedMemorySize, LDS_BYTES) != hipSuccess) { fprintf(stderr, "kernel_launch: hipFuncSetAttribute failed\n"); grid = -1; return; }
        (void)hipGetLastError();
        grid = cus;
    }
    if (grid < 0) return;
    if (hipMemsetAsync((char*)d_ws + WS_CTL, 0, CTL_ZERO_BYTES, stream) != hipSuccess) return;
    Args a{};
    for (int i = 0; i < 10; ++i) a.in[i] = (const float*)d_in[i];
    a.out = (float*)d_out; a.ws = (unsigned char*)d_ws;
#if MK_PER_STEP
    for (int s = 0; s < NSTEPS; ++s) { a.ph_lo = s; a.ph_hi = s + 1; hipLaunchKernelGGL(fwd_kernel, dim3(grid), dim3(NTHR), LDS_BYTES, stream, a); }
#else
    a.ph_lo = 0; a.ph_hi = NSTEPS; hipLaunchKernelGGL(fwd_kernel, dim3(grid), dim3(NTHR), LDS_BYTES, stream, a);
#endif
}
```

Before: 2.655 ms.

## Precompute sigmoid merge gates in in-proj epilogue with fragment-ordered layout

The input-projection GEMM epilogue now splits its output. Mixer columns go to a narrower projection buffer with row stride 5376 instead of 8448. The three merge-gate columns have their sigmoid applied in the epilogue and are stored as bf16 in a separate buffer, laid out in the branch GEMM's accumulator fragment order. The branch GEMM's gate epilogue then reads contiguous per-thread 16-byte chunks and computes the ratio with one reciprocal, replacing exp-based sigmoids on strided reads. The aim is to cut gate-scaling cost and strided traffic, at the cost of an extra sigmoid-then-rounding step that changes numerics slightly.

```diff
diff --git a/kernel.hip b/kernel.hip
--- a/kernel.hip
+++ b/kernel.hip
@@ -66,36 +66,69 @@
                     *(u32x4*)(rowp + bj * HALF) = w; } }
     }
 };
+struct EpiInProj {
+    static constexpr bool PERM = true, AFTER_DRAIN = false, MID = false;
+    static constexpr int NMIX = 21;
+    bf16_t* O; int ldc; unsigned char* G; size_t gstride;
+    __device__ __forceinline__ void operator()(const f32x4 (&acc)[2][2][4][2], const Unit& u, int wr, int wc, int fr, int fq) const {
+        if (u.pn < NMIX) {
+            const int row0 = u.pm * BM + wr * 64 + fr; const int col0 = u.pn * BM + wc * 32 + 8 * fq;
+#pragma unroll
+            for (int ai = 0; ai < 2; ++ai)
+#pragma unroll
+                for (int m = 0; m < 4; ++m) { bf16_t* rowp = O + (size_t)(row0 + ai * HALF + m * 16) * ldc + col0;
+#pragma unroll
+                    for (int bj = 0; bj < 2; ++bj) { const f32x4 v0 = acc[ai][bj][m][0], v1 = acc[ai][bj][m][1];
+                        u32x4 w; w.x = cvt_pk_bf16(v0[0], v0[1]); w.y = cvt_pk_bf16(v0[2], v0[3]); w.z = cvt_pk_bf16(v1[0], v1[1]); w.w = cvt_pk_bf16(v1[2], v1[3]);
+                        *(u32x4*)(rowp + bj * HALF) = w; } }
+        } else {
+            const int t = u.pn - NMIX, g = t >> 2, pc = t & 3;
+            unsigned char* gp = G + (size_t)g * gstride + (size_t)((u.pm * 4 + pc) * 16) * 8192 + ((wr * 4 + wc) * 64 + fq * 16 + fr) * 16;
+#pragma unroll
+            for (int ai = 0; ai < 2; ++ai)
+#pragma unroll
+                for (int m = 0; m < 4; ++m)
+#pragma unroll
+                    for (int bj = 0; bj < 2; ++bj) { const f32x4 v0 = acc[ai][bj][m][0], v1 = acc[ai][bj][m][1];
+                        float sg[8] = {v0[0], v0[1], v0[2], v0[3], v1[0], v1[1], v1[2], v1[3]};
+#pragma unroll
+                        for (int e = 0; e < 8; ++e) sg[e] = __builtin_amdgcn_rcpf(1.0f + __expf(-sg[e]));
+                        u32x4 w; w.x = cvt_pk_bf16(sg[0], sg[1]); w.y = cvt_pk_bf16(sg[2], sg[3]); w.z = cvt_pk_bf16(sg[4], sg[5]); w.w = cvt_pk_bf16(sg[6], sg[7]);
+                        *(u32x4*)(gp + ((ai * 4 + m) * 2 + bj) * 8192) = w; }
+        }
+    }
+};
 struct EpiGate {
     static constexpr bool PERM = true, AFTER_DRAIN = false, MID = true;
-    static constexpr int LDG = 8448;
-    bf16_t* O; int ldc; const bf16_t* G;
+    bf16_t* O; int ldc; const unsigned char* G; size_t gstride;
     __device__ __forceinline__ void scale(f32x4 (&acc)[2][2][4][2], const Unit& u, int which, int wr, int wc, int fr, int fq) const {
-        unsigned off0 = ((unsigned)(u.pm * BM + wr * 64 + fr) * (unsigned)LDG + (unsigned)(u.pn * BM + wc * 32 + 8 * fq)) * 2u;
+        unsigned off0 = (unsigned)((u.pm * 4 + u.pn) * 16) * 8192u + (unsigned)(((wr * 4 + wc) * 64 + fq * 16 + fr) * 16);
         asm volatile("" : "+v"(off0));
-        const char* gb = (const char*)G + (size_t)((which == 3 ? 2 : which - 1) * 1024) * 2;
-#pragma unroll
-        for (int ai = 0; ai < 2; ++ai)
-#pragma unroll
-            for (int m = 0; m < 4; ++m) {
-#pragma unroll
-                for (int bj = 0; bj < 2; ++bj) {
-                    const unsigned off = off0 + (unsigned)((ai * HALF + m * 16) * LDG * 2 + bj * HALF * 2);
-                    const u32x4 wa = *(const u32x4*)(gb + off);
-                    const u32x4 wb = *(const u32x4*)(gb + off + 2048);
-                    float a[8] = {bflo(wa.x), bfhi(wa.x), bflo(wa.y), bfhi(wa.y), bflo(wa.z), bfhi(wa.z), bflo(wa.w), bfhi(wa.w)};
-                    float b[8] = {bflo(wb.x), bfhi(wb.x), bflo(wb.y), bfhi(wb.y), bflo(wb.z), bfhi(wb.z), bflo(wb.w), bfhi(wb.w)};
-                    float f[8];
-#pragma unroll
-                    for (int e = 0; e < 8; ++e) {
-                        const float ea = __expf(-a[e]);
-                        if (which == 3) f[e] = __builtin_amdgcn_rcpf(1.0f + ea);
-                        else { const float eb = __expf(-b[e]); f[e] = (1.0f + eb) * __builtin_amdgcn_rcpf(1.0f + ea); }
-                    }
-                    f32x4 v0 = acc[ai][bj][m][0], v1 = acc[ai][bj][m][1];
-                    v0[0] *= f[0]; v0[1] *= f[1]; v0[2] *= f[2]; v0[3] *= f[3]; v1[0] *= f[4]; v1[1] *= f[5]; v1[2] *= f[6]; v1[3] *= f[7];
-                    acc[ai][bj][m][0] = v0; acc[ai][bj][m][1] = v1; }
-                asm volatile("" ::: "memory"); }
+        const unsigned char* ga = G + (size_t)(which == 3 ? 2 : which - 1) * gstride; const unsigned char* gb = ga + gstride;
+#pragma unroll
+        for (int kq = 0; kq < 4; ++kq) {
+            u32x4 wa[4], wb[4];
+#pragma unroll
+            for (int j = 0; j < 4; ++j) { wa[j] = *(const u32x4*)(ga + off0 + (kq * 4 + j) * 8192); if (which != 3) wb[j] = *(const u32x4*)(gb + off0 + (kq * 4 + j) * 8192); }
+#pragma unroll
+            for (int j = 0; j < 4; ++j) {
+                const int k = kq * 4 + j, ai = k >> 3, m = (k >> 1) & 3, bj = k & 1;
+                const float a[8] = {bflo(wa[j].x), bfhi(wa[j].x), bflo(wa[j].y), bfhi(wa[j].y), bflo(wa[j].z), bfhi(wa[j].z), bflo(wa[j].w), bfhi(wa[j].w)};
+                float f[8];
+                if (which == 3) {
+#pragma unroll
+                    for (int e = 0; e < 8; ++e) f[e] = a[e];
+                } else {
+                    const float b[8] = {bflo(wb[j].x), bfhi(wb[j].x), bflo(wb[j].y), bfhi(wb[j].y), bflo(wb[j].z), bfhi(wb[j].z), bflo(wb[j].w), bfhi(wb[j].w)};
+#pragma unroll
+                    for (int e = 0; e < 8; ++e) f[e] = a[e] * __builtin_amdgcn_rcpf(b[e]);
+                }
+                f32x4 v0 = acc[ai][bj][m][0], v1 = acc[ai][bj][m][1];
+                v0[0] *= f[0]; v0[1] *= f[1]; v0[2] *= f[2]; v0[3] *= f[3]; v1[0] *= f[4]; v1[1] *= f[5]; v1[2] *= f[6]; v1[3] *= f[7];
+                acc[ai][bj][m][0] = v0; acc[ai][bj][m][1] = v1;
+            }
+            asm volatile("" ::: "memory");
+        }
     }
     __device__ __forceinline__ void mid(f32x4 (&acc)[2][2][4][2], const Unit& u, int which, int wr, int wc, int fr, int fq) const { scale(acc, u, which, wr, wc, fr, fq); }
     __device__ __forceinline__ void operator()(f32x4 (&acc)[2][2][4][2], const Unit& u, int wr, int wc, int fr, int fq) const {
@@ -239,6 +272,7 @@
 constexpr int NWAVES = 8, NTHR = 512;
 constexpr int D = 1024, BATCH = 16, SEQ = 2048, BLK = 128, NMETA = 16, PADF = 112, LP = 2176;
 constexpr int PW = 8448;
+constexpr int PP = 5376;
 constexpr int HB = 8, MH = HB * SEQ, NCB = SEQ / BLK;
 constexpr int C_AQ = 0, C_AK = 512, C_AV = 640, C_AG = 768, C_RQ = 1280, C_RK = 1792, C_RV = 2304, C_RG = 2816, C_CB = 3328, C_CC = 3840, C_CX = 4352, C_CG = 4864, C_MG = 5376;
 constexpr int BRW = 1536;
@@ -255,14 +289,15 @@
 constexpr size_t WS_BR = 78 * MiB;
 constexpr size_t WS_H = 126 * MiB;
 constexpr size_t WS_PROJ = 190 * MiB;
+constexpr size_t WS_GATE = 358 * MiB, GATE_G_BYTES = (size_t)MH * D * 2;
 constexpr size_t WS_KV = 454 * MiB;
 constexpr size_t WS_PROJM = 470 * MiB;
 constexpr size_t WS_BRM = 473 * MiB;
-constexpr size_t WS_MIXM = 474 * MiB, WS_YM = WS_MIXM + 64 * 1024, WS_XNM = WS_YM + 64 * 1024, WS_KVM = WS_XNM + 64 * 1024;
+constexpr size_t WS_MIXM = 474 * MiB, WS_YM = WS_MIXM + 64 * 1024, WS_XNM = WS_YM + 64 * 1024, WS_KVM = WS_XNM + 64 * 1024, WS_GM = WS_KVM + 128 * 1024;
 constexpr size_t WS_END = 476 * MiB;
 static_assert(WS_WIN + 2 * WIN_BYTES <= WS_WBR && WS_WBR + 2 * WBR_BYTES <= WS_WOUT && WS_WOUT + 2 * WOUT_BYTES <= WS_ROT && WS_ROT + (size_t)LP * 64 * 8 <= WS_XN, "ws map 1");
-static_assert(WS_XN + (size_t)MH * D * 2 <= WS_BR && WS_BR + (size_t)MH * BRW * 2 <= WS_H && WS_H + (size_t)MH * D * 4 <= WS_PROJ && WS_PROJ + (size_t)MH * PW * 2 <= WS_KV && WS_KV + (size_t)HB * 4 * NCB * 32768 <= WS_PROJM, "ws map 2");
-static_assert(WS_PROJM + (size_t)128 * PW * 2 <= WS_BRM && WS_BRM + (size_t)128 * BRW * 2 <= WS_MIXM && WS_KVM + 4 * 32768 <= WS_END, "ws map 3");
+static_assert(WS_XN + (size_t)MH * D * 2 <= WS_BR && WS_BR + (size_t)MH * BRW * 2 <= WS_H && WS_H + (size_t)MH * D * 4 <= WS_PROJ && WS_PROJ + (size_t)MH * PP * 2 <= WS_GATE && WS_GATE + 3 * GATE_G_BYTES <= WS_KV && WS_KV + (size_t)HB * 4 * NCB * 32768 <= WS_PROJM, "ws map 2");
+static_assert(WS_PROJM + (size_t)128 * PP * 2 <= WS_BRM && WS_BRM + (size_t)128 * BRW * 2 <= WS_MIXM && WS_GM + 16 * 3072 * 2 <= WS_END, "ws map 3");
 constexpr int CW_TMO = 0, CW_CODE = 1, CW_BAR = 4096;
 
 constexpr int RING_OFF = 0, RING_BYTES = 131072;
@@ -419,7 +454,7 @@
         const float ang = (float)(idx - PADF) * theta;
         rc[e] = (float)cos((double)ang); rs[e] = (float)sin((double)ang);
     }
-    { v4u* pz = (v4u*)(a.ws + WS_PROJM); const v4u z4 = zero4(); for (int i = blockIdx.x * NTHR + tid; i < PADF * PW * 2 / 16; i += gridDim.x * NTHR) pz[i] = z4; }
+    { v4u* pz = (v4u*)(a.ws + WS_PROJM); const v4u z4 = zero4(); for (int i = blockIdx.x * NTHR + tid; i < PADF * PP * 2 / 16; i += gridDim.x * NTHR) pz[i] = z4; }
     xn_from_input(a, 0, gw, NGW, lane);
 }
 
@@ -462,19 +497,21 @@
 }
 __device__ __forceinline__ void meta_inproj_task(const Args& a, int layer, int nt, int lane) {
     const f32x4 acc = small16_dot((const bf16*)(a.ws + WS_XNM), D, (const bf16*)(a.ws + WS_WIN + layer * WIN_BYTES) + (size_t)(16 * nt) * D, D, D, lane);
-    bf16* o = (bf16*)(a.ws + WS_PROJM) + (size_t)(PADF + 4 * (lane >> 4)) * PW + 16 * nt + (lane & 15);
-#pragma unroll
-    for (int r = 0; r < 4; ++r) o[(size_t)r * PW] = (bf16)f2bf(acc[r]);
+    const int col = 16 * nt + (lane & 15);
+    bf16* o = col < PP ? (bf16*)(a.ws + WS_PROJM) + (size_t)(PADF + 4 * (lane >> 4)) * PP + col : (bf16*)(a.ws + WS_GM) + (size_t)(4 * (lane >> 4)) * 3072 + (col - PP);
+    const size_t ld = col < PP ? PP : 3072;
+#pragma unroll
+    for (int r = 0; r < 4; ++r) o[(size_t)r * ld] = (bf16)f2bf(acc[r]);
 }
 __device__ __forceinline__ void meta_branch_task(const Args& a, int layer, int nt, int lane) {
-    const bf16* PM = (const bf16*)(a.ws + WS_PROJM) + (size_t)PADF * PW; const bf16* BM = (const bf16*)(a.ws + WS_BRM) + (size_t)PADF * BRW;
+    const bf16* GM = (const bf16*)(a.ws + WS_GM); const bf16* BM = (const bf16*)(a.ws + WS_BRM) + (size_t)PADF * BRW;
     const bf16* W = (const bf16*)(a.ws + WS_WBR + layer * WBR_BYTES) + (size_t)(16 * nt) * BRW;
     float o[4] = {0.f, 0.f, 0.f, 0.f};
 #pragma unroll
     for (int g = 0; g < 3; ++g) {
         const f32x4 acc = small16_dot(BM + g * 512, BRW, W + g * 512, BRW, 512, lane);
 #pragma unroll
-        for (int r = 0; r < 4; ++r) { const float mg = bf2f(PM[(size_t)(4 * (lane >> 4) + r) * PW + C_MG + g * 1024 + 16 * nt + (lane & 15)]); o[r] += acc[r] / (1.0f + __expf(-mg)); }
+        for (int r = 0; r < 4; ++r) { const float mg = bf2f(GM[(size_t)(4 * (lane >> 4) + r) * 3072 + g * 1024 + 16 * nt + (lane & 15)]); o[r] += acc[r] / (1.0f + __expf(-mg)); }
     }
     bf16* op = (bf16*)(a.ws + WS_MIXM) + (size_t)(4 * (lane >> 4)) * D + 16 * nt + (lane & 15);
 #pragma unroll
@@ -492,7 +529,7 @@
     Chunk k;
     const bf16* PROJ = (const bf16*)(ws + WS_PROJ); const bf16* PM = (const bf16*)(ws + WS_PROJM);
     if (c < 0) { k.cur = PM; k.prev = nullptr; k.br = (bf16*)(ws + WS_BRM); k.cur_from = PADF; k.prev_from = BLK; k.idx0 = 0; }
-    else { const size_t r0 = (size_t)bl * SEQ + (size_t)c * BLK; k.cur = PROJ + r0 * PW; k.prev = c > 0 ? k.cur - (size_t)BLK * PW : PM; k.br = (bf16*)(ws + WS_BR) + r0 * BRW; k.cur_from = 0; k.prev_from = c > 0 ? 0 : PADF; k.idx0 = BLK + c * BLK; }
+    else { const size_t r0 = (size_t)bl * SEQ + (size_t)c * BLK; k.cur = PROJ + r0 * PP; k.prev = c > 0 ? k.cur - (size_t)BLK * PP : PM; k.br = (bf16*)(ws + WS_BR) + r0 * BRW; k.cur_from = 0; k.prev_from = c > 0 ? 0 : PADF; k.idx0 = BLK + c * BLK; }
     return k;
 }
 typedef float f32x16 __attribute__((ext_vector_type(16)));
@@ -512,14 +549,14 @@
 #pragma unroll
     for (int k4 = 0; k4 < 4; ++k4) {
         const int it = tid + k4 * NTHR, c = it >> 3, ch = it & 7; v4u v = zero4();
-        if (c >= BLK) v = *(const v4u*)(ck.cur + (size_t)(c - BLK) * PW + C_AK + hk * 64 + ch * 8);
-        else if (ck.prev) v = *(const v4u*)(ck.prev + (size_t)c * PW + C_AK + hk * 64 + ch * 8);
+        if (c >= BLK) v = *(const v4u*)(ck.cur + (size_t)(c - BLK) * PP + C_AK + hk * 64 + ch * 8);
+        else if (ck.prev) v = *(const v4u*)(ck.prev + (size_t)c * PP + C_AK + hk * 64 + ch * 8);
         *(LAS v4u*)(lds + AT_K_OFF + c * AT_KP + ch * 16) = v;
     }
 #pragma unroll
     for (int k2 = 0; k2 < 2; ++k2) {
         const int it = tid + k2 * NTHR, ch = it >> 7, i = it & 127, c0 = 2 * i; v4u v0 = zero4(), v1 = v0;
-        if (c0 >= BLK || ck.prev) { const bf16* p = (c0 >= BLK ? ck.cur + (size_t)(c0 - BLK) * PW : ck.prev + (size_t)c0 * PW) + C_AV + hk * 64 + ch * 8; v0 = *(const v4u*)p; v1 = *(const v4u*)(p + PW); }
+        if (c0 >= BLK || ck.prev) { const bf16* p = (c0 >= BLK ? ck.cur + (size_t)(c0 - BLK) * PP : ck.prev + (size_t)c0 * PP) + C_AV + hk * 64 + ch * 8; v0 = *(const v4u*)p; v1 = *(const v4u*)(p + PP); }
         const unsigned e0[4] = {v0.x, v0.y, v0.z, v0.w}, e1[4] = {v1.x, v1.y, v1.z, v1.w};
 #pragma unroll
         for (int k = 0; k < 4; ++k) {
@@ -535,7 +572,7 @@
     const LAS float* biasd = (const LAS float*)(lds + AT_BIAS_OFF) + g * 128;
     for (int qb2 = 0; qb2 < 2; ++qb2) {
         const int r0 = 64 * qh + 32 * qb2;
-        const bf16* qrow = ck.cur + (size_t)(r0 + q) * PW;
+        const bf16* qrow = ck.cur + (size_t)(r0 + q) * PP;
         bf16x8 qf[4];
 #pragma unroll
         for (int ks = 0; ks < 4; ++ks) qf[ks] = *(const bf16x8*)(qrow + C_AQ + hq * 64 + 16 * ks + 8 * h);
@@ -616,7 +653,7 @@
         for (int e = 0; e < 4; ++e) { const float ua = bflo(cc[e]) * bflo(xx[e]), ub = bfhi(cc[e]) * bfhi(xx[e]); if (k == 2) { u2[2 * e] = ua; u2[2 * e + 1] = ub; } else { u1[2 * e] = ua; u1[2 * e + 1] = ub; } }
     }
     for (int k = 0; k < CV_RUN; ++k) {
-        const bf16* p = cur + (size_t)k * PW + lane * 8;
+        const bf16* p = cur + (size_t)k * PP + lane * 8;
         const v4u c = *(const v4u*)(p + C_CC), x = *(const v4u*)(p + C_CX), b = *(const v4u*)(p + C_CB), gt = *(const v4u*)(p + C_CG);
         const unsigned cc[4] = {c.x, c.y, c.z, c.w}, xx[4] = {x.x, x.y, x.z, x.w}, bb[4] = {b.x, b.y, b.z, b.w}, gg[4] = {gt.x, gt.y, gt.z, gt.w};
         unsigned ow[4];
@@ -633,12 +670,12 @@
 __device__ __forceinline__ void conv_run(const Args& a, int layer, int item, int lane) {
     const bf16* PROJ = (const bf16*)(a.ws + WS_PROJ); const bf16* PM = (const bf16*)(a.ws + WS_PROJM);
     if (item < MH / CV_RUN) {
-        const size_t r = (size_t)item * CV_RUN; const bf16* cur = PROJ + r * PW;
+        const size_t r = (size_t)item * CV_RUN; const bf16* cur = PROJ + r * PP;
         const bool first = (item % (SEQ / CV_RUN)) == 0;
-        conv_item(a, layer, cur, first ? PM + (size_t)127 * PW : cur - PW, first ? PM + (size_t)126 * PW : cur - 2 * (size_t)PW, (bf16*)(a.ws + WS_BR) + r * BRW, lane);
+        conv_item(a, layer, cur, first ? PM + (size_t)127 * PP : cur - PP, first ? PM + (size_t)126 * PP : cur - 2 * (size_t)PP, (bf16*)(a.ws + WS_BR) + r * BRW, lane);
     } else {
-        const int r = PADF + (item - MH / CV_RUN) * CV_RUN; const bf16* cur = PM + (size_t)r * PW;
-        conv_item(a, layer, cur, cur - PW, cur - 2 * (size_t)PW, (bf16*)(a.ws + WS_BRM) + (size_t)r * BRW, lane);
+        const int r = PADF + (item - MH / CV_RUN) * CV_RUN; const bf16* cur = PM + (size_t)r * PP;
+        conv_item(a, layer, cur, cur - PP, cur - 2 * (size_t)PP, (bf16*)(a.ws + WS_BRM) + (size_t)r * BRW, lane);
     }
 }
 constexpr int RT_P = 272;
@@ -648,8 +685,8 @@
 template <bool W_KP, bool W_KZT>
 __device__ __forceinline__ void ret_stage_k(const bf16* cur, int cidx0, const float* rc, const float* rs, LAS unsigned char* lds, int hd, float l2g, int wave, int lane) {
     const int c = wave, jp = lane, j0 = 2 * jp;
-    const bf16* p = cur + (size_t)j0 * PW + C_RK + hd * 128 + c * 8;
-    const v4u a0 = *(const v4u*)p, a1 = *(const v4u*)(p + 64), b0 = *(const v4u*)(p + PW), b1 = *(const v4u*)(p + PW + 64);
+    const bf16* p = cur + (size_t)j0 * PP + C_RK + hd * 128 + c * 8;
+    const v4u a0 = *(const v4u*)p, a1 = *(const v4u*)(p + 64), b0 = *(const v4u*)(p + PP), b1 = *(const v4u*)(p + PP + 64);
     const int idx0 = cidx0 + j0;
     const f32x4 ca0 = *(const f32x4*)(rc + idx0 * 64 + c * 8), ca1 = *(const f32x4*)(rc + idx0 * 64 + c * 8 + 4), sa0 = *(const f32x4*)(rs + idx0 * 64 + c * 8), sa1 = *(const f32x4*)(rs + idx0 * 64 + c * 8 + 4);
     const f32x4 cb0 = *(const f32x4*)(rc + (idx0 + 1) * 64 + c * 8), cb1 = *(const f32x4*)(rc + (idx0 + 1) * 64 + c * 8 + 4), sb0 = *(const f32x4*)(rs + (idx0 + 1) * 64 + c * 8), sb1 = *(const f32x4*)(rs + (idx0 + 1) * 64 + c * 8 + 4);
@@ -685,8 +722,8 @@
 #pragma unroll
     for (int cc = 0; cc < 2; ++cc) {
         const int c = wave + 8 * cc, j0 = 2 * lane;
-        const bf16* p = cur + (size_t)j0 * PW + C_RV + hd * 128 + c * 8;
-        const v4u v0 = *(const v4u*)p, v1 = *(const v4u*)(p + PW);
+        const bf16* p = cur + (size_t)j0 * PP + C_RV + hd * 128 + c * 8;
+        const v4u v0 = *(const v4u*)p, v1 = *(const v4u*)(p + PP);
         const unsigned e0[4] = {v0.x, v0.y, v0.z, v0.w}, e1[4] = {v1.x, v1.y, v1.z, v1.w};
 #pragma unroll
         for (int k = 0; k < 4; ++k) {
@@ -758,7 +795,7 @@
     bf16x8 qf[8];
     {
         const int il = 32 * it + q, idx = ck.idx0 + il;
-        const bf16* p = ck.cur + (size_t)il * PW + C_RQ + hd * 128;
+        const bf16* p = ck.cur + (size_t)il * PP + C_RQ + hd * 128;
 #pragma unroll
         for (int ks = 0; ks < 4; ++ks) {
             const int d0 = 16 * ks + 8 * h;
@@ -836,7 +873,7 @@
         const float mean = 0.5f * (m0 + m1), dm = m0 - m1;
         const float var = (q0 + q1 + 32.0f * dm * dm) * (1.0f / 128.0f);
         const float rstd = 1.0f / sqrtf(var + GN_EPS);
-        const bf16* grp = ck.cur + (size_t)(32 * it + q) * PW + C_RG + hd * 128; bf16* orp = ck.br + (size_t)(32 * it + q) * BRW + 512 + hd * 128;
+        const bf16* grp = ck.cur + (size_t)(32 * it + q) * PP + C_RG + hd * 128; bf16* orp = ck.br + (size_t)(32 * it + q) * BRW + 512 + hd * 128;
 #pragma unroll
         for (int eb = 0; eb < 2; ++eb)
 #pragma unroll
@@ -879,8 +916,8 @@
             for (int nt = gw; nt < PW / 16; nt += NGW) meta_inproj_task(args, layer, nt, lane);
             pg8::Gemm g{(const pg8::bf16_t*)(args.ws + WS_XN), (const pg8::bf16_t*)(args.ws + WS_WIN + layer * WIN_BYTES), MH, PW, D};
             pg8::StaticOrder S; S.init(MH, PW, G, bid);
-            pg8::EpiBf16 E{(pg8::bf16_t*)(args.ws + WS_PROJ), PW};
-            pg8::gemm_phase<pg8::EpiBf16, pg8::StaticOrder, true, true>(lds + RING_OFF, g, S, E, tid);
+            pg8::EpiInProj E{(pg8::bf16_t*)(args.ws + WS_PROJ), PP, args.ws + WS_GATE, GATE_G_BYTES};
+            pg8::gemm_phase<pg8::EpiInProj, pg8::StaticOrder, true, true>(lds + RING_OFF, g, S, E, tid);
         } else if (ph == 1) {
             const int NATT = HB * NCB * 2 + (layer == 0 ? 2 : 0), NKV = HB * 4 * NCB + 4, NCV = MH / CV_RUN + (layer == 0 ? 2 : 0);
             for (int rep = 0; rep < PROBE_ATT; ++rep) for (int u = bid; u < NATT; u += G) {
@@ -902,7 +939,7 @@
             if (layer == 0 && wave == 0 && bid < D / 16) meta_branch_task(args, layer, bid, lane);
             pg8::Gemm g{(const pg8::bf16_t*)(args.ws + WS_BR), (const pg8::bf16_t*)(args.ws + WS_WBR + layer * WBR_BYTES), MH, D, BRW};
             pg8::StaticOrder S; S.init(MH, D, G, bid);
-            pg8::EpiGate E{(pg8::bf16_t*)(args.ws + WS_XN), D, (const pg8::bf16_t*)(args.ws + WS_PROJ) + C_MG};
+            pg8::EpiGate E{(pg8::bf16_t*)(args.ws + WS_XN), D, args.ws + WS_GATE, GATE_G_BYTES};
             pg8::gemm_phase<pg8::EpiGate, pg8::StaticOrder, true, true>(lds + RING_OFF, g, S, E, tid);
         } else if (ph == 4) {
             if (layer == 0 && wave == 0 && bid < D / 16) meta_out_task(args, layer, bid, lane);
```

After: 2.509 ms. 1.06x faster.
